# Kernel optimization log

Measured on AMD Instinct MI355X. Metric: run time of the kernel, lower is better.

## Reference

```python
"""One inference step of a hybrid diffusion / flow-matching backbone: DEPTH layers of a trunk whose token mixers run as parallel branches (multi-head latent attention, Conformer convolution module, short gated convolution, Fourier mixing) merged by per-channel sigmoid gates, followed by a SwiGLU FFN, all adaLN-modulated. The context is an un-noised prefix that passes through the same weights.

Inputs:
  x_prompt    (BATCH, SEQ, D_MODEL)          context tokens of new requests (group i)
  x_sample    (DEC_BATCH, DEC_SEQ, D_MODEL)  noisy latent grid tokens (group ii)
  cache_ckv   (DEC_BATCH, DEPTH, PAST_LEN, KV_LORA)  normalised compressed context latents per layer
  cache_krope (DEC_BATCH, DEPTH, PAST_LEN, QK_ROPE)  context decoupled rotary keys per layer (no position applied)
  c           (DEC_BATCH, D_MODEL)           conditioning vector of the latent requests
  then the learned constant c_ctx (D_MODEL,) and the per-layer weights (leading dim DEPTH).
Returns the tuple (y_prompt, y_sample, new_ckv, new_krope):
  y_prompt  (BATCH, SEQ, D_MODEL)
  y_sample  (DEC_BATCH, DEC_SEQ, D_MODEL)
  new_ckv   (BATCH, DEPTH, SEQ, KV_LORA)
  new_krope (BATCH, DEPTH, SEQ, QK_ROPE)
"""
import jax, jax.numpy as jnp
from jax import lax

D_MODEL = 1024
BATCH = 16
SEQ = 256
DEPTH = 2
DEC_BATCH = 2
DEC_SEQ = 2048
PAST_LEN = 256

GRID_W = 64
N_HEADS = 8
QK_NOPE = 64
QK_ROPE = 32
V_HEAD = 64
Q_LORA = 384
KV_LORA = 256
AXIS_ROPE = QK_ROPE // 2
ROPE_THETA = 10000.0
Q_BLOCK = 128
W_CONF = D_MODEL // 4
CONF_K = 31
W_SC = D_MODEL // 4
SC_K = 3
W_FN = D_MODEL // 4
FN_GROUPS = 4
FN_GROUP_W = W_FN // FN_GROUPS
N_BRANCH = 4
FF_HIDDEN = ((8 * D_MODEL // 3 + 255) // 256) * 256
EPS = 1e-6
OFF_QA = 0
OFF_KVA = OFF_QA + Q_LORA
OFF_CONF = OFF_KVA + KV_LORA + QK_ROPE
OFF_SC = OFF_CONF + 2 * W_CONF
OFF_FN = OFF_SC + 3 * W_SC
OFF_GATE = OFF_FN + W_FN
IN_COLS = OFF_GATE + N_BRANCH * D_MODEL


def _rmsnorm(x, g):
    xf = x.astype(jnp.float32)
    y = xf * lax.rsqrt(jnp.mean(xf * xf, axis=-1, keepdims=True) + EPS)
    return (y * g.astype(jnp.float32)).astype(x.dtype)


def _layernorm(x, g, b):
    xf = x.astype(jnp.float32)
    mu = jnp.mean(xf, axis=-1, keepdims=True)
    var = jnp.mean(jnp.square(xf - mu), axis=-1, keepdims=True)
    y = (xf - mu) * lax.rsqrt(var + EPS)
    return (y * g.astype(jnp.float32) + b.astype(jnp.float32)).astype(x.dtype)


def _dwconv(x, w):
    k = w.shape[0]
    return lax.conv_general_dilated(
        x, w[:, None, :].astype(x.dtype), window_strides=(1,),
        padding=[(k // 2, k // 2)], dimension_numbers=('NWC', 'WIO', 'NWC'),
        feature_group_count=x.shape[-1])


def _axial_rope_tables(n_tokens):
    rows = n_tokens // GRID_W
    row_pos = jnp.repeat(jnp.arange(rows, dtype=jnp.float32), GRID_W)
    col_pos = jnp.tile(jnp.arange(GRID_W, dtype=jnp.float32), rows)
    inv = ROPE_THETA ** (-jnp.arange(0, AXIS_ROPE, 2, dtype=jnp.float32) / AXIS_ROPE)
    ang_r = row_pos[:, None] * inv
    ang_c = col_pos[:, None] * inv
    return (jnp.cos(ang_r), jnp.sin(ang_r), jnp.cos(ang_c), jnp.sin(ang_c))


def _rotate(x, cos, sin):
    half = x.shape[-1] // 2
    x1, x2 = x[..., :half], x[..., half:]
    cos = cos.astype(x.dtype)
    sin = sin.astype(x.dtype)
    return jnp.concatenate([x1 * cos - x2 * sin, x2 * cos + x1 * sin], axis=-1)


def _apply_axial_rope(x, tabs):
    cr, sr, cc, sc = tabs
    shape = (x.shape[1],) + (1,) * (x.ndim - 3) + (AXIS_ROPE // 2,)
    xr = _rotate(x[..., :AXIS_ROPE], cr.reshape(shape), sr.reshape(shape))
    xc = _rotate(x[..., AXIS_ROPE:], cc.reshape(shape), sc.reshape(shape))
    return jnp.concatenate([xr, xc], axis=-1)


def _attend(q, k, v):
    b, lq, h, dqk = q.shape
    scale = dqk ** -0.5
    nb = lq // Q_BLOCK
    qb = q.reshape(b, nb, Q_BLOCK, h, dqk).transpose(1, 0, 2, 3, 4)

    def one_block(qi):
        s = jnp.einsum('bqhd,bkhd->bhqk', qi, k, preferred_element_type=jnp.float32) * scale
        p = jax.nn.softmax(s, axis=-1).astype(v.dtype)
        return jnp.einsum('bhqk,bkhd->bqhd', p, v)

    o = lax.map(one_block, qb)
    return o.transpose(1, 0, 2, 3, 4).reshape(b, lq, h, v.shape[-1])


def _mla_keys(c_kv, k_rope, w_kvb):
    b, l, _ = c_kv.shape
    kv = (c_kv @ w_kvb).reshape(b, l, N_HEADS, QK_NOPE + V_HEAD)
    k = jnp.concatenate(
        [kv[..., :QK_NOPE], jnp.broadcast_to(k_rope[:, :, None, :], (b, l, N_HEADS, QK_ROPE))], axis=-1)
    return k, kv[..., QK_NOPE:]


def _fourier(u):
    b, l, _ = u.shape
    ug = u.reshape(b, l, FN_GROUPS, FN_GROUP_W).astype(jnp.float32)
    f = jnp.fft.fft2(ug, axes=(1, 3), norm='ortho').real
    return f.reshape(b, l, W_FN).astype(u.dtype)


def _token_mixers(h, lp, rope, ctx):
    b, l, _ = h.shape
    proj = h @ lp['w_in']
    q_a = proj[..., OFF_QA:OFF_KVA]
    c_kv = _rmsnorm(proj[..., OFF_KVA:OFF_KVA + KV_LORA], lp['g_kva'])
    k_rope = proj[..., OFF_KVA + KV_LORA:OFF_CONF]
    conf_in = proj[..., OFF_CONF:OFF_SC]
    sc_in = proj[..., OFF_SC:OFF_FN]
    fn_in = proj[..., OFF_FN:OFF_GATE]
    gates = jax.nn.sigmoid(proj[..., OFF_GATE:].reshape(b, l, N_BRANCH, D_MODEL))

    q = (_rmsnorm(q_a, lp['g_qa']) @ lp['w_qb']).reshape(b, l, N_HEADS, QK_NOPE + QK_ROPE)
    q_nope, q_rope = q[..., :QK_NOPE], q[..., QK_NOPE:]
    k_rope_pos = k_rope
    if rope is not None:
        q_rope = _apply_axial_rope(q_rope, rope)
        k_rope_pos = _apply_axial_rope(k_rope, rope)
    k, v = _mla_keys(c_kv, k_rope_pos, lp['w_kvb'])
    if ctx is not None:
        k_ctx, v_ctx = _mla_keys(ctx[0], ctx[1], lp['w_kvb'])
        k = jnp.concatenate([k_ctx, k], axis=1)
        v = jnp.concatenate([v_ctx, v], axis=1)
    o = _attend(jnp.concatenate([q_nope, q_rope], axis=-1), k, v)
    y_a = o.reshape(b, l, N_HEADS * V_HEAD) @ lp['w_o_mla']

    u = conf_in[..., :W_CONF] * jax.nn.sigmoid(conf_in[..., W_CONF:])
    u = _dwconv(u, lp['w_conf_dw']) + lp['b_conf_dw']
    u = jax.nn.silu(_layernorm(u, lp['g_conf_ln'], lp['b_conf_ln']))
    y_b = u @ lp['w_conf_pw']

    gb, gc, xs = jnp.split(sc_in, 3, axis=-1)
    y_c = (gb * _dwconv(gc * xs, lp['w_sc_conv'])) @ lp['w_sc_out']

    y_d = _fourier(fn_in) @ lp['w_fn']

    merged = (gates[..., 0, :] * y_a + gates[..., 1, :] * y_b
              + gates[..., 2, :] * y_c + gates[..., 3, :] * y_d)
    return merged @ lp['w_out'], (c_kv, k_rope)


def _swiglu(h, lp):
    return (jax.nn.silu(h @ lp['w_ffn_gate']) * (h @ lp['w_ffn_up'])) @ lp['w_ffn_down']


def _block(x, mod, lp, rope, ctx):
    sh1, sc1, g1, sh2, sc2, g2 = jnp.split(mod, 6, axis=-1)
    h = _rmsnorm(x, lp['g_norm1']) * (1 + sc1) + sh1
    y, ctx_kv = _token_mixers(h, lp, rope, ctx)
    x = x + g1 * y
    h = _rmsnorm(x, lp['g_norm2']) * (1 + sc2) + sh2
    x = x + g2 * _swiglu(h, lp)
    return x, ctx_kv


def setup_inputs(seed: int = 0) -> dict:
    key = jax.random.key(seed)
    ks = iter(jax.random.split(key, 40))

    def nrm(shape, scale):
        return jax.random.normal(next(ks), shape, jnp.float32) * scale

    def gain(shape):
        return 1.0 + nrm(shape, 0.02)

    d = D_MODEL
    return {
        'x_prompt': nrm((BATCH, SEQ, d), 1.0),
        'x_sample': nrm((DEC_BATCH, DEC_SEQ, d), 1.0),
        'cache_ckv': nrm((DEC_BATCH, DEPTH, PAST_LEN, KV_LORA), 1.0),
        'cache_krope': nrm((DEC_BATCH, DEPTH, PAST_LEN, QK_ROPE), 1.0),
        'c': nrm((DEC_BATCH, d), 1.0),
        'c_ctx': nrm((d,), 1.0),
        'w_ada': nrm((DEPTH, d, 6 * d), 0.5 * d ** -0.5),
        'b_ada': nrm((DEPTH, 6 * d), 0.01),
        'g_norm1': gain((DEPTH, d)),
        'g_norm2': gain((DEPTH, d)),
        'w_in': nrm((DEPTH, d, IN_COLS), d ** -0.5),
        'g_qa': gain((DEPTH, Q_LORA)),
        'w_qb': nrm((DEPTH, Q_LORA, N_HEADS * (QK_NOPE + QK_ROPE)), Q_LORA ** -0.5),
        'g_kva': gain((DEPTH, KV_LORA)),
        'w_kvb': nrm((DEPTH, KV_LORA, N_HEADS * (QK_NOPE + V_HEAD)), KV_LORA ** -0.5),
        'w_o_mla': nrm((DEPTH, N_HEADS * V_HEAD, d), (N_HEADS * V_HEAD) ** -0.5),
        'w_conf_dw': nrm((DEPTH, CONF_K, W_CONF), CONF_K ** -0.5),
        'b_conf_dw': nrm((DEPTH, W_CONF), 0.01),
        'g_conf_ln': gain((DEPTH, W_CONF)),
        'b_conf_ln': nrm((DEPTH, W_CONF), 0.01),
        'w_conf_pw': nrm((DEPTH, W_CONF, d), W_CONF ** -0.5),
        'w_sc_conv': nrm((DEPTH, SC_K, W_SC), SC_K ** -0.5),
        'w_sc_out': nrm((DEPTH, W_SC, d), W_SC ** -0.5),
        'w_fn': nrm((DEPTH, W_FN, d), W_FN ** -0.5),
        'w_out': nrm((DEPTH, d, d), d ** -0.5),
        'w_ffn_gate': nrm((DEPTH, d, FF_HIDDEN), d ** -0.5),
        'w_ffn_up': nrm((DEPTH, d, FF_HIDDEN), d ** -0.5),
        'w_ffn_down': nrm((DEPTH, FF_HIDDEN, d), FF_HIDDEN ** -0.5),
        'g_final': gain((d,)),
    }


def reference(x_prompt, x_sample, cache_ckv, cache_krope, c, c_ctx, w_ada, b_ada,
              g_norm1, g_norm2, w_in, g_qa, w_qb, g_kva, w_kvb, w_o_mla,
              w_conf_dw, b_conf_dw, g_conf_ln, b_conf_ln, w_conf_pw,
              w_sc_conv, w_sc_out, w_fn, w_out, w_ffn_gate, w_ffn_up, w_ffn_down, g_final):
    rope = _axial_rope_tables(x_sample.shape[1])
    xp = x_prompt
    xs = x_sample
    new_ckv = []
    new_krope = []
    for l in range(DEPTH):
        lp = {
            'g_norm1': g_norm1[l], 'g_norm2': g_norm2[l], 'w_in': w_in[l],
            'g_qa': g_qa[l], 'w_qb': w_qb[l], 'g_kva': g_kva[l], 'w_kvb': w_kvb[l],
            'w_o_mla': w_o_mla[l], 'w_conf_dw': w_conf_dw[l], 'b_conf_dw': b_conf_dw[l],
            'g_conf_ln': g_conf_ln[l], 'b_conf_ln': b_conf_ln[l], 'w_conf_pw': w_conf_pw[l],
            'w_sc_conv': w_sc_conv[l], 'w_sc_out': w_sc_out[l], 'w_fn': w_fn[l],
            'w_out': w_out[l], 'w_ffn_gate': w_ffn_gate[l], 'w_ffn_up': w_ffn_up[l],
            'w_ffn_down': w_ffn_down[l],
        }
        mod_ctx = (jax.nn.silu(c_ctx) @ w_ada[l] + b_ada[l])[None, None, :]
        mod_lat = (jax.nn.silu(c) @ w_ada[l] + b_ada[l])[:, None, :]
        xp, (ckv_l, krope_l) = _block(xp, mod_ctx, lp, None, None)
        new_ckv.append(ckv_l)
        new_krope.append(krope_l)
        xs, _ = _block(xs, mod_lat, lp, rope, (cache_ckv[:, l], cache_krope[:, l]))
    y_prompt = _rmsnorm(xp, g_final)
    y_sample = _rmsnorm(xs, g_final)
    ckv_out = jnp.stack(new_ckv, axis=1)
    krope_out = jnp.stack(new_krope, axis=1)
    return (y_prompt, y_sample, ckv_out, krope_out)
```

## Files before the change

kernel.hip:

```cpp
#include <hip/hip_runtime.h>
#include <hip/hip_bf16.h>
#include <cstdio>
#include <cstdint>

#ifndef MK_N_LAUNCHES
#define MK_N_LAUNCHES 1
#endif
#ifndef PROBE_MASK
#define PROBE_MASK 0
#endif

#define LAS __attribute__((address_space(3)))
#define GAS __attribute__((address_space(1)))
typedef unsigned short bf16_t;
typedef short bf16x8 __attribute__((ext_vector_type(8)));
typedef short s16x4 __attribute__((ext_vector_type(4)));
typedef float f32x4 __attribute__((ext_vector_type(4)));
typedef float f32x2 __attribute__((ext_vector_type(2)));
typedef float f32x16 __attribute__((ext_vector_type(16)));
typedef unsigned u32x4 __attribute__((ext_vector_type(4)));
typedef unsigned u32x2 __attribute__((ext_vector_type(2)));

constexpr int D = 1024, NCTX = 4096, NLAT = 4096, MROWS = 8192, DEPTH = 2;
constexpr int SEQ = 256, DEC_SEQ = 2048, PAST = 256, NBC = 16, NBL = 2;
constexpr int NH = 8, QKN = 64, QKR = 32, VH = 64, QL = 384, KVL = 256;
constexpr int IN_COLS = 6304, FF = 2816;
constexpr int OFF_KVA = 384, OFF_KR = 640, OFF_CONF = 672, OFF_SC = 1184, OFF_FN = 1952, OFF_GATE = 2208;
constexpr int PROJ_LD = 2464;
constexpr int WIN_N = 6656;
constexpr int KVROWS = 8704;
constexpr float EPS = 1e-6f;
constexpr float QSCALE = 0.10206207261596577f * 1.4426950408889634f;

constexpr size_t al256(size_t x) { return (x + 255) & ~(size_t)255; }
constexpr size_t WS_CTL = 0, CTL_ZERO_BYTES = 65536;
constexpr size_t WS_MOD = 65536;
constexpr size_t WS_ROPE = WS_MOD + al256(2 * 3 * 6144 * 4);
constexpr size_t WS_DFTL = WS_ROPE + 4096;
constexpr size_t WS_DFTC = WS_DFTL + (size_t)2048 * 4096 * 2;
constexpr size_t WS_W = WS_DFTC + (size_t)256 * 512 * 2;
constexpr size_t W_IN = 0;
constexpr size_t W_QB = W_IN + (size_t)WIN_N * 1024 * 2;
constexpr size_t W_KVB = W_QB + (size_t)768 * 384 * 2;
constexpr size_t W_O = W_KVB + (size_t)1024 * 256 * 2;
constexpr size_t W_CPW = W_O + (size_t)1024 * 512 * 2;
constexpr size_t W_SCO = W_CPW + (size_t)1024 * 256 * 2;
constexpr size_t W_FN = W_SCO + (size_t)1024 * 256 * 2;
constexpr size_t W_OUT = W_FN + (size_t)1024 * 256 * 2;
constexpr size_t W_GU = W_OUT + (size_t)1024 * 1024 * 2;
constexpr size_t W_DN = W_GU + (size_t)5632 * 1024 * 2;
constexpr size_t W_LAYER = W_DN + (size_t)1024 * 2816 * 2;
constexpr size_t WS_XN = WS_W + 2 * W_LAYER;
constexpr size_t XN_QN = 0, XN_CKV = XN_QN + (size_t)MROWS * 384 * 2, XN_KR = XN_CKV + (size_t)KVROWS * 256 * 2, XN_UC = XN_KR + (size_t)KVROWS * 32 * 2;
static_assert(XN_UC + (size_t)MROWS * 256 * 2 <= (size_t)MROWS * 1024 * 2, "XN overlay");
constexpr size_t WS_PROJ = WS_XN + (size_t)MROWS * 1024 * 2;
constexpr size_t PJ_Q = 0, PJ_KV = PJ_Q + (size_t)MROWS * 768 * 2, PJ_O = PJ_KV + (size_t)KVROWS * 1024 * 2;
static_assert(PJ_O + (size_t)MROWS * 512 * 2 <= (size_t)MROWS * PROJ_LD * 2, "PROJ overlay");
constexpr size_t WS_GATES = WS_PROJ + (size_t)MROWS * PROJ_LD * 2;
constexpr size_t WS_SC = WS_GATES + (size_t)MROWS * 4096 * 2;
constexpr size_t WS_PQL = WS_SC + (size_t)MROWS * 256 * 2;
constexpr size_t WS_PQC = WS_PQL + (size_t)2 * 256 * 4096 * 2;
constexpr size_t WS_F = WS_PQC + (size_t)16 * 256 * 512 * 2;
constexpr size_t WS_DFTP = WS_F + (size_t)MROWS * 256 * 2;
constexpr size_t WS_END = WS_DFTP + (size_t)2 * 8 * 2048 * 256 * 4;
static_assert(WS_END <= 268435456, "workspace map exceeds 256 MiB");

constexpr int RING_BYTES = 131072, MISC_OFF = RING_BYTES, LDS_BYTES = 147456;

__device__ __forceinline__ unsigned cvt_pk_bf16(float lo, float hi) { unsigned r; asm volatile("v_cvt_pk_bf16_f32 %0, %1, %2" : "=v"(r) : "v"(lo), "v"(hi)); return r; }
__device__ __forceinline__ float bf_lo(unsigned u) { return __uint_as_float(u << 16); }
__device__ __forceinline__ float bf_hi(unsigned u) { return __uint_as_float(u & 0xffff0000u); }
__device__ __forceinline__ float bf1(bf16_t u) { return __uint_as_float((unsigned)u << 16); }
__device__ __forceinline__ bf16_t f2bf(float f) { return (bf16_t)(cvt_pk_bf16(f, 0.f) & 0xffffu); }
__device__ __forceinline__ float sigmoidf_(float x) { return __builtin_amdgcn_rcpf(1.f + __expf(-x)); }
__device__ __forceinline__ float wave_sum(float v) {
#pragma unroll
    for (int o = 1; o < 64; o <<= 1) v += __shfl_xor(v, o);
    return v;
}
#define LDS_WAIT() asm volatile("s_waitcnt lgkmcnt(0)" ::: "memory")
#define VM_WAIT() asm volatile("s_waitcnt vmcnt(0)" ::: "memory")

namespace pg8 {
constexpr int BM = 256, BK = 64, HALF = 128, HTB = HALF * BK * 2, STAGE_BYTES = 8 * HTB;
__device__ __forceinline__ int lds_byte(int r, int c) { const int st = (r >> 4) * 2 + (c >> 5), rr = r & 15, cc = c & 31, ob = rr * 64 + cc * 2; return st * 1024 + (ob ^ (((ob >> 9) & 1) << 5)); }
__device__ __forceinline__ void stage_rc(int b, int& R, int& C) { const int st = b / 1024, sb = b % 1024, swz = sb ^ (((sb >> 9) & 1) << 5); R = (st >> 1) * 16 + swz / 64; C = (st & 1) * 32 + (swz % 64) / 2; }
__device__ __forceinline__ int perm32(int rho) { const int n = rho >> 4, i = rho & 15; return 8 * (i >> 2) + 4 * n + (i & 3); }

struct Unit { int pm, pn, z; };
struct Job {
    const char* A; const char* Bt; int lda, ldb, K; long a_lo, a_hi, b_lo, b_hi;
    int nM, nN, nZ;
    int kind;
    void* o0; void* o1; const void* p0; const void* p1; int ldc; long zso; int aux;
};
enum { EK_PROJ = 0, EK_Q, EK_BF16, EK_F32, EK_MERGE, EK_RESID, EK_SWIGLU };

struct Order {
    int nM, nN, nZ, nwg, G, c;
    __device__ __forceinline__ void init(const Job& j, int G_, int c_) { nM = j.nM; nN = j.nN; nZ = j.nZ; nwg = nM * nN * nZ; G = G_; c = c_; }
    __device__ __forceinline__ bool next(int i, Unit& u) const {
        const long L = (long)i * G + c; if (L >= nwg) return false;
        if (nZ > 1) { const int per = nM * nN; u.z = (int)L / per; const int r = (int)L % per; u.pn = r / nM; u.pm = r % nM; return true; }
        constexpr int NXCD = 8, WGM = 8;
        int wgid = (int)L; { const int q = nwg / NXCD, r = nwg % NXCD, xcd = wgid % NXCD, off = wgid / NXCD; wgid = (xcd < r ? xcd * (q + 1) : r * (q + 1) + (xcd - r) * q) + off; }
        const int nig = WGM * nN, gid = wgid / nig, fm = gid * WGM, gsz = (nM - fm) < WGM ? (nM - fm) : WGM;
        u.pm = fm + ((wgid % nig) % gsz); u.pn = (wgid % nig) / gsz; u.z = 0; return true;
    }
};

__device__ __forceinline__ void epilogue(const Job& J, const f32x4 (&acc)[2][2][4][2], const Unit& u, int wr, int wc, int fr, int fq) {
    const int row0 = u.pm * BM + wr * 64 + fr;
    const int cl = wc * 32 + 8 * fq;
    if (J.kind == EK_PROJ) {
        const bool isg = u.pn >= 10;
        bf16_t* base = isg ? (bf16_t*)J.o1 : (bf16_t*)J.o0; const int ldc = isg ? 4096 : PROJ_LD;
        const int col0 = (isg ? (u.pn - 10) * BM : u.pn * BM) + cl;
#pragma unroll
        for (int ai = 0; ai < 2; ++ai)
#pragma unroll
            for (int m = 0; m < 4; ++m) { bf16_t* rowp = base + (size_t)(row0 + ai * HALF + m * 16) * ldc + col0;
#pragma unroll
                for (int bj = 0; bj < 2; ++bj) { f32x4 v0 = acc[ai][bj][m][0], v1 = acc[ai][bj][m][1];
                    if (isg) {
#pragma unroll
                        for (int e = 0; e < 4; ++e) { v0[e] = sigmoidf_(v0[e]); v1[e] = sigmoidf_(v1[e]); } }
                    u32x4 w; w.x = cvt_pk_bf16(v0[0], v0[1]); w.y = cvt_pk_bf16(v0[2], v0[3]); w.z = cvt_pk_bf16(v1[0], v1[1]); w.w = cvt_pk_bf16(v1[2], v1[3]);
                    if (isg || col0 + bj * HALF + 8 <= PROJ_LD) *(u32x4*)(rowp + bj * HALF) = w; } }
    } else if (J.kind == EK_Q) {
        bf16_t* Q = (bf16_t*)J.o0; const float* rope = (const float*)J.p0; const bool lat = u.pm >= 16;
#pragma unroll
        for (int bj = 0; bj < 2; ++bj) {
            const int G = 8 * u.pn + 4 * bj + wc; const bool isrope = lat && (G % 3 == 2);
#pragma unroll
            for (int ai = 0; ai < 2; ++ai)
#pragma unroll
                for (int m = 0; m < 4; ++m) { const int row = row0 + ai * HALF + m * 16;
                    float v[8];
#pragma unroll
                    for (int e = 0; e < 4; ++e) { v[e] = acc[ai][bj][m][0][e] * QSCALE; v[4 + e] = acc[ai][bj][m][1][e] * QSCALE; }
                    if (isrope) { const int t = (row - NCTX) & (DEC_SEQ - 1); const int pos = (fq < 2) ? (t >> 6) : (t & 63);
                        const f32x4* cs = (const f32x4*)(rope + pos * 16);
                        const f32x4 c0 = cs[0], c1 = cs[1], c2 = cs[2], c3 = cs[3];
                        const float cc[8] = {c0[0], c0[2], c1[0], c1[2], c2[0], c2[2], c3[0], c3[2]}, ss[8] = {c0[1], c0[3], c1[1], c1[3], c2[1], c2[3], c3[1], c3[3]};
#pragma unroll
                        for (int e = 0; e < 8; ++e) { const float p = __shfl_xor(v[e], 16); v[e] = (fq & 1) ? (v[e] * cc[e] + p * ss[e]) : (v[e] * cc[e] - p * ss[e]); } }
                    u32x4 w; w.x = cvt_pk_bf16(v[0], v[1]); w.y = cvt_pk_bf16(v[2], v[3]); w.z = cvt_pk_bf16(v[4], v[5]); w.w = cvt_pk_bf16(v[6], v[7]);
                    *(u32x4*)(Q + (size_t)row * 768 + u.pn * BM + bj * HALF + cl) = w; } }
    } else if (J.kind == EK_BF16) {
        bf16_t* O = (bf16_t*)J.o0 + (size_t)u.z * J.zso;
#pragma unroll
        for (int ai = 0; ai < 2; ++ai)
#pragma unroll
            for (int m = 0; m < 4; ++m) { bf16_t* rowp = O + (size_t)(row0 + ai * HALF + m * 16) * J.ldc + u.pn * BM + cl;
#pragma unroll
                for (int bj = 0; bj < 2; ++bj) { const f32x4 v0 = acc[ai][bj][m][0], v1 = acc[ai][bj][m][1];
                    u32x4 w; w.x = cvt_pk_bf16(v0[0], v0[1]); w.y = cvt_pk_bf16(v0[2], v0[3]); w.z = cvt_pk_bf16(v1[0], v1[1]); w.w = cvt_pk_bf16(v1[2], v1[3]);
                    *(u32x4*)(rowp + bj * HALF) = w; } }
    } else if (J.kind == EK_F32) {
        float* O = (float*)J.o0 + (size_t)u.z * J.zso;
#pragma unroll
        for (int ai = 0; ai < 2; ++ai)
#pragma unroll
            for (int m = 0; m < 4; ++m) { float* rowp = O + (size_t)(row0 + ai * HALF + m * 16) * J.ldc + u.pn * BM + cl;
#pragma unroll
                for (int bj = 0; bj < 2; ++bj) { *(f32x4*)(rowp + bj * HALF) = acc[ai][bj][m][0]; *(f32x4*)(rowp + bj * HALF + 4) = acc[ai][bj][m][1]; } }
    } else if (J.kind == EK_MERGE) {
        const bf16_t* gates = (const bf16_t*)J.p0 + J.aux * 1024; float* M = (float*)J.o0; bf16_t* MB = (bf16_t*)J.o1;
#pragma unroll
        for (int ai = 0; ai < 2; ++ai)
#pragma unroll
            for (int m = 0; m < 4; ++m) { const size_t row = (size_t)(row0 + ai * HALF + m * 16);
#pragma unroll
                for (int bj = 0; bj < 2; ++bj) { const int col = u.pn * BM + bj * HALF + cl;
                    const u32x4 g = *(const u32x4*)(gates + row * 4096 + col);
                    f32x4 v0 = acc[ai][bj][m][0], v1 = acc[ai][bj][m][1];
                    v0[0] *= bf_lo(g.x); v0[1] *= bf_hi(g.x); v0[2] *= bf_lo(g.y); v0[3] *= bf_hi(g.y); v1[0] *= bf_lo(g.z); v1[1] *= bf_hi(g.z); v1[2] *= bf_lo(g.w); v1[3] *= bf_hi(g.w);
                    float* mp = M + row * 1024 + col;
                    if (J.aux > 0) { v0 += *(const f32x4*)mp; v1 += *(const f32x4*)(mp + 4); }
                    if (J.aux < 3) { *(f32x4*)mp = v0; *(f32x4*)(mp + 4) = v1; }
                    else { u32x4 w; w.x = cvt_pk_bf16(v0[0], v0[1]); w.y = cvt_pk_bf16(v0[2], v0[3]); w.z = cvt_pk_bf16(v1[0], v1[1]); w.w = cvt_pk_bf16(v1[2], v1[3]); *(u32x4*)(MB + row * 1024 + col) = w; } } }
    } else if (J.kind == EK_RESID) {
        float* X = (float*)J.o0; const float* XI = (const float*)J.p1; const int mi = u.pm < 16 ? 0 : (u.pm < 24 ? 1 : 2); const float* gv = (const float*)J.p0 + mi * 6144 + J.aux;
#pragma unroll
        for (int bj = 0; bj < 2; ++bj) { const int col = u.pn * BM + bj * HALF + cl; const f32x4 g0 = *(const f32x4*)(gv + col), g1 = *(const f32x4*)(gv + col + 4);
#pragma unroll
            for (int ai = 0; ai < 2; ++ai)
#pragma unroll
                for (int m = 0; m < 4; ++m) { float* xp = X + (size_t)(row0 + ai * HALF + m * 16) * 1024 + col; const float* xi = XI + (size_t)(row0 + ai * HALF + m * 16) * 1024 + col;
                    const f32x4 a = *(const f32x4*)xi, b = *(const f32x4*)(xi + 4);
                    *(f32x4*)xp = a + g0 * acc[ai][bj][m][0]; *(f32x4*)(xp + 4) = b + g1 * acc[ai][bj][m][1]; } }
    } else {
        bf16_t* ACT = (bf16_t*)J.o0;
#pragma unroll
        for (int ai = 0; ai < 2; ++ai)
#pragma unroll
            for (int m = 0; m < 4; ++m) { f32x4 v0, v1;
#pragma unroll
                for (int e = 0; e < 4; ++e) { const float g0 = acc[ai][0][m][0][e], g1 = acc[ai][0][m][1][e]; v0[e] = g0 * sigmoidf_(g0) * acc[ai][1][m][0][e]; v1[e] = g1 * sigmoidf_(g1) * acc[ai][1][m][1][e]; }
                u32x4 w; w.x = cvt_pk_bf16(v0[0], v0[1]); w.y = cvt_pk_bf16(v0[2], v0[3]); w.z = cvt_pk_bf16(v1[0], v1[1]); w.w = cvt_pk_bf16(v1[2], v1[3]);
                *(u32x4*)(ACT + (size_t)(row0 + ai * HALF + m * 16) * FF + u.pn * HALF + cl) = w; }
    }
}

__device__ __forceinline__ void gemm_phase(LAS unsigned char* lds, const Job& g, const Order& S, const int tid) {
    const int wid = __builtin_amdgcn_readfirstlane(tid >> 6), lane = tid & 63, wr = wid >> 2, wc = wid & 3, fr = lane & 15, fq = lane >> 4;
    const int K = g.K, nt = K / BK;
    unsigned voffA[2], voffB[2];
#pragma unroll
    for (int i = 0; i < 2; ++i) { int R, C; stage_rc(tid * 16 + i * 8192, R, C); const int Rb = (R & ~31) + perm32(R & 31);
        voffA[i] = (unsigned)(R * g.lda + C) * 2u; voffB[i] = (unsigned)(Rb * g.ldb + C) * 2u; }
    const size_t kstep = (size_t)(BK * 2);
    const size_t hstepA = (size_t)HALF * g.lda * 2, hstepB = (size_t)HALF * g.ldb * 2;
    const size_t tstepA = 2 * hstepA, tstepB = 2 * hstepB;
    const unsigned ldsw = (unsigned)wid * 1024u;
    const int aoff = lds_byte(wr * 64 + fr, fq * 8), boff = lds_byte(wc * 32 + fr, fq * 8);
#define PG8_SA(b, h) (((b) * 2 + (h)) * HTB)
#define PG8_SB(b, h) ((4 + (b) * 2 + (h)) * HTB)
#define PG8_STAGE(bufoff, gbase, voff) do { _Pragma("unroll") for (int _i = 0; _i < 2; ++_i) \
        __builtin_amdgcn_global_load_lds((const unsigned*)((const char*)(gbase) + (voff)[_i]), (LAS unsigned*)(lds + (bufoff) + ldsw + _i * 8192), 16, 0, 0); } while (0)
#define PG8_LDA(dst, b, h) do { _Pragma("unroll") for (int m = 0; m < 4; ++m) _Pragma("unroll") for (int k = 0; k < 2; ++k) dst[m][k] = *(const LAS bf16x8*)(lds + PG8_SA(b, h) + aoff + m * 2048 + k * 1024); } while (0)
#define PG8_LDB(dst, b, h) do { _Pragma("unroll") for (int n = 0; n < 2; ++n) _Pragma("unroll") for (int k = 0; k < 2; ++k) dst[n][k] = *(const LAS bf16x8*)(lds + PG8_SB(b, h) + boff + n * 2048 + k * 1024); } while (0)
#define PG8_MMA(ai, bj, At, Bt) do { __builtin_amdgcn_s_setprio(1); _Pragma("unroll") for (int m = 0; m < 4; ++m) _Pragma("unroll") for (int n = 0; n < 2; ++n) _Pragma("unroll") for (int k = 0; k < 2; ++k) \
        acc[ai][bj][m][n] = __builtin_amdgcn_mfma_f32_16x16x32_bf16(Bt[n][k], At[m][k], acc[ai][bj][m][n], 0, 0, 0); __builtin_amdgcn_s_setprio(0); } while (0)
#define PG8_WAIT_V(n) asm volatile("s_waitcnt vmcnt(" #n ")" ::: "memory")
#define PG8_WAIT_L(n) asm volatile("s_waitcnt lgkmcnt(" #n ")" ::: "memory")
#define PG8_BAR __builtin_amdgcn_s_barrier()
#define PG8_SCHED __builtin_amdgcn_sched_barrier(0)
#define PG8_UA(u) (g.A + (size_t)((u).z & 7) * g.a_lo + (size_t)((u).z >> 3) * g.a_hi + (size_t)(u).pm * tstepA)
#define PG8_UB(u) (g.Bt + (size_t)((u).z & 7) * g.b_lo + (size_t)((u).z >> 3) * g.b_hi + (size_t)(u).pn * tstepB)
    Unit cur, nxt; int ui = 0;
    if (!S.next(0, cur)) return;
    f32x4 acc[2][2][4][2];
#pragma unroll
    for (int a = 0; a < 2; ++a)
#pragma unroll
        for (int b = 0; b < 2; ++b)
#pragma unroll
            for (int m = 0; m < 4; ++m)
#pragma unroll
                for (int n = 0; n < 2; ++n) acc[a][b][m][n] = (f32x4){0.f, 0.f, 0.f, 0.f};
    bf16x8 At[4][2], B0[2][2], B1[2][2];
    const char* cA = PG8_UA(cur); const char* cB = PG8_UB(cur);
    PG8_STAGE(PG8_SB(0, 0), cB, voffB); PG8_STAGE(PG8_SB(0, 1), cB + hstepB, voffB); PG8_STAGE(PG8_SA(0, 0), cA, voffA); PG8_STAGE(PG8_SA(0, 1), cA + hstepA, voffA);
    if (wr == 1) PG8_BAR;
    PG8_WAIT_V(2); PG8_BAR;
    PG8_STAGE(PG8_SB(1, 0), cB + kstep, voffB); PG8_STAGE(PG8_SA(1, 0), cA + kstep, voffA); PG8_STAGE(PG8_SB(1, 1), cB + hstepB + kstep, voffB);
    PG8_WAIT_V(6); PG8_BAR;
    for (;;) {
        const bool has_next = S.next(ui + 1, nxt);
        const char* nA = has_next ? PG8_UA(nxt) : cA; const char* nB = has_next ? PG8_UB(nxt) : cB;
        for (int t = 0; t < nt; t += 2) {
            const bool last = (t == nt - 2);
            const char* a1 = cA + (size_t)(t + 1) * kstep;
            const char* a2 = last ? nA : cA + (size_t)(t + 2) * kstep; const char* b2 = last ? nB : cB + (size_t)(t + 2) * kstep;
            const char* a3 = a2 + kstep; const char* b3 = b2 + kstep;
            PG8_LDB(B0, 0, 0); PG8_LDB(B1, 0, 1); PG8_SCHED; PG8_LDA(At, 0, 0); PG8_STAGE(PG8_SA(1, 1), a1 + hstepA, voffA);
            PG8_WAIT_V(8); PG8_WAIT_L(0); PG8_BAR; PG8_MMA(0, 0, At, B0); PG8_MMA(0, 1, At, B1); PG8_BAR; PG8_SCHED;
            PG8_LDA(At, 0, 1); PG8_STAGE(PG8_SB(0, 0), b2, voffB); PG8_STAGE(PG8_SB(0, 1), b2 + hstepB, voffB); PG8_STAGE(PG8_SA(0, 0), a2, voffA);
            PG8_WAIT_V(8); PG8_WAIT_L(0); PG8_BAR; PG8_MMA(1, 0, At, B0); PG8_MMA(1, 1, At, B1); PG8_BAR; PG8_SCHED;
            PG8_LDB(B0, 1, 0); PG8_LDB(B1, 1, 1); PG8_SCHED; PG8_LDA(At, 1, 0); PG8_STAGE(PG8_SA(0, 1), a2 + hstepA, voffA);
            PG8_WAIT_V(8); PG8_WAIT_L(0); PG8_BAR; PG8_MMA(0, 0, At, B0); PG8_MMA(0, 1, At, B1); PG8_BAR; PG8_SCHED;
            PG8_LDA(At, 1, 1); PG8_STAGE(PG8_SB(1, 0), b3, voffB); PG8_STAGE(PG8_SB(1, 1), b3 + hstepB, voffB); PG8_STAGE(PG8_SA(1, 0), a3, voffA);
            PG8_WAIT_V(8); PG8_WAIT_L(0); PG8_BAR; PG8_MMA(1, 0, At, B0); PG8_MMA(1, 1, At, B1); PG8_BAR; PG8_SCHED;
        }
        if (wr == 0) PG8_BAR;
        epilogue(g, acc, cur, wr, wc, fr, fq);
        if (!has_next) break;
#pragma unroll
        for (int a = 0; a < 2; ++a)
#pragma unroll
            for (int b = 0; b < 2; ++b)
#pragma unroll
                for (int m = 0; m < 4; ++m)
#pragma unroll
                    for (int n = 0; n < 2; ++n) acc[a][b][m][n] = (f32x4){0.f, 0.f, 0.f, 0.f};
        cur = nxt; cA = nA; cB = nB; ++ui;
        if (wr == 1) PG8_BAR;
    }
    PG8_WAIT_V(0);
    PG8_BAR;
#undef PG8_SA
#undef PG8_SB
#undef PG8_STAGE
#undef PG8_LDA
#undef PG8_LDB
#undef PG8_MMA
#undef PG8_WAIT_V
#undef PG8_WAIT_L
#undef PG8_BAR
#undef PG8_SCHED
#undef PG8_UA
#undef PG8_UB
}
}

namespace attn {
constexpr int KSLOT = 12288, VSLOT = 8192, BUFB = 2 * KSLOT + 2 * VSLOT;
constexpr int LDS_WS = 2 * BUFB;
constexpr int LDS_CM = LDS_WS + 2048;
constexpr int LDS_CL = LDS_CM + 1024;
constexpr int LDS_OST = LDS_CL + 512;
constexpr int LDS_END = LDS_OST + 8 * 4096;
static_assert(LDS_END <= RING_BYTES, "attention LDS");
__device__ __forceinline__ int crow(int r, int hi) { return (r & 3) + 8 * (r >> 2) + 4 * hi; }
__device__ __forceinline__ void glds16(const void* gsrc, unsigned lds_dst) { unsigned keep;
    asm volatile("s_mov_b32 %0, m0\n\ts_mov_b32 m0, %2\n\ts_nop 0\n\tglobal_load_lds_dwordx4 %1, off\n\ts_mov_b32 m0, %0" : "=&s"(keep) : "v"(gsrc), "s"(lds_dst) : "memory"); }
typedef __bf16 bf16x2_t __attribute__((ext_vector_type(2)));
__device__ __forceinline__ unsigned cvtpk_s(float lo, float hi) { f32x2 v = {lo, hi}; bf16x2_t b = __builtin_convertvector(v, bf16x2_t); return __builtin_bit_cast(unsigned, b); }
typedef LAS const char* lds_cptr;
typedef short v4i16_t __attribute__((ext_vector_type(4)));
__device__ __forceinline__ s16x4 vtr(lds_cptr p) { return __builtin_bit_cast(s16x4, __builtin_amdgcn_ds_read_tr16_b64_v4i16((LAS v4i16_t*)p)); }
__device__ __forceinline__ float swapmax(float m) { auto rr = __builtin_amdgcn_permlane32_swap(__float_as_uint(m), __float_as_uint(m), false, false); return fmaxf(__uint_as_float(rr[0]), __uint_as_float(rr[1])); }
__device__ __forceinline__ float swapsum(float m) { auto rr = __builtin_amdgcn_permlane32_swap(__float_as_uint(m), __float_as_uint(m), false, false); return __uint_as_float(rr[0]) + __uint_as_float(rr[1]); }

struct Tensors { const bf16_t* Q; const bf16_t* KV; const bf16_t* KR; bf16_t* O; };

__device__ __forceinline__ void dma_step(const Tensors& T, int krow0, int h, unsigned ldsbuf, int wid, int lane) {
#pragma unroll
    for (int i = 0; i < 5; ++i) {
        const int p = wid + 8 * i;
        const void* src; unsigned dst;
        if (p < 24) { const int j = p / 12, c = p % 12; const int row = krow0 + j * 64 + lane;
            src = (c < 8) ? (const void*)(T.KV + (size_t)row * 1024 + h * 128 + c * 8) : (const void*)(T.KR + (size_t)row * 32 + (c - 8) * 8);
            dst = ldsbuf + j * KSLOT + c * 1024; }
        else { const int pv = p - 24, j = pv >> 3, q = pv & 7; const int row = krow0 + j * 64 + 16 * (q & 3) + (lane >> 2);
            src = (const void*)(T.KV + (size_t)row * 1024 + h * 128 + 64 + (q >> 2) * 32 + (lane & 3) * 8);
            dst = ldsbuf + 2 * KSLOT + j * VSLOT + q * 1024; }
        glds16(src, (unsigned)__builtin_amdgcn_readfirstlane(dst));
    }
}

__device__ __forceinline__ void unit(const Tensors& T, int qrow0, int krow0, int nsteps, int h, char* shm, const int tid) {
    const int lane = tid & 63, r32 = lane & 31, hi = lane >> 5; const int wid = __builtin_amdgcn_readfirstlane(tid >> 6);
    const int qb = wid & 3, kh = wid >> 2;
    const unsigned lds0 = (unsigned)(uintptr_t)shm;
    float* wsf = (float*)(shm + LDS_WS) + wid * 64;
    dma_step(T, krow0, h, lds0, wid, lane);
    const bf16_t* Qw = T.Q + (size_t)(qrow0 + qb * 32 + r32) * 768 + h * 96 + hi * 8;
    bf16x8 qr[6];
#pragma unroll
    for (int d0 = 0; d0 < 6; ++d0) qr[d0] = *(const bf16x8*)(Qw + d0 * 16);
    float mhat = 0.f, l_reg = 0.f; f32x16 o[2]; o[0] = f32x16{}; o[1] = f32x16{}; f32x16 negm = f32x16{};
    const lds_cptr shm3 = (lds_cptr)shm;
    for (int s = 0; s < nsteps; ++s) {
        asm volatile("s_waitcnt vmcnt(0)" ::: "memory"); __builtin_amdgcn_s_barrier(); asm volatile("" ::: "memory");
        if (s + 1 < nsteps) dma_step(T, krow0 + (s + 1) * 128, h, lds0 + ((s + 1) & 1) * BUFB, wid, lane);
        const int bufo = (s & 1) * BUFB;
        const lds_cptr kp = shm3 + bufo + kh * KSLOT + hi * 1024 + r32 * 16;
        const lds_cptr vp = shm3 + bufo + 2 * KSLOT + kh * VSLOT + ((lane >> 4) & 1) * 32 + (lane & 3) * 8 + (4 * hi + ((lane & 15) >> 2)) * 64;
        f32x16 p0, p1;
#pragma unroll
        for (int d0 = 0; d0 < 6; ++d0) {
            const bf16x8 b0 = *(const LAS bf16x8*)(kp + d0 * 2048), b1 = *(const LAS bf16x8*)(kp + d0 * 2048 + 512);
            if (d0 == 0) { p0 = __builtin_amdgcn_mfma_f32_32x32x16_bf16(b0, qr[0], negm, 0, 0, 0); p1 = __builtin_amdgcn_mfma_f32_32x32x16_bf16(b1, qr[0], negm, 0, 0, 0); }
            else { p0 = __builtin_amdgcn_mfma_f32_32x32x16_bf16(b0, qr[d0], p0, 0, 0, 0); p1 = __builtin_amdgcn_mfma_f32_32x32x16_bf16(b1, qr[d0], p1, 0, 0, 0); } }
        float rm = fmaxf(p0[0], p1[0]);
#pragma unroll
        for (int r = 1; r < 16; ++r) rm = fmaxf(rm, fmaxf(p0[r], p1[r]));
        rm = swapmax(rm);
        bool resc = false;
        if (s == 0 || __any(rm > 8.0f)) {
            const float dl = (s == 0) ? rm : fmaxf(rm, 0.f); mhat += dl;
#pragma unroll
            for (int r = 0; r < 16; ++r) { p0[r] -= dl; p1[r] -= dl; negm[r] = -mhat; }
            if (s != 0) { const float f = __builtin_amdgcn_exp2f(-dl); l_reg *= f; if (hi == 0) wsf[r32] = f; resc = true; }
        }
        float sacc = 0.f;
#pragma unroll
        for (int r = 0; r < 16; ++r) { p0[r] = __builtin_amdgcn_exp2f(p0[r]); p1[r] = __builtin_amdgcn_exp2f(p1[r]); sacc += p0[r] + p1[r]; }
        l_reg += sacc;
        if (resc) { asm volatile("s_waitcnt lgkmcnt(0)" ::: "memory");
#pragma unroll
            for (int d_ = 0; d_ < 2; ++d_)
#pragma unroll
                for (int r = 0; r < 16; ++r) o[d_][r] *= wsf[crow(r, hi)]; }
        u32x4 pw[4];
        pw[0] = (u32x4){cvtpk_s(p0[0], p0[1]), cvtpk_s(p0[2], p0[3]), cvtpk_s(p0[4], p0[5]), cvtpk_s(p0[6], p0[7])};
        pw[1] = (u32x4){cvtpk_s(p0[8], p0[9]), cvtpk_s(p0[10], p0[11]), cvtpk_s(p0[12], p0[13]), cvtpk_s(p0[14], p0[15])};
        pw[2] = (u32x4){cvtpk_s(p1[0], p1[1]), cvtpk_s(p1[2], p1[3]), cvtpk_s(p1[4], p1[5]), cvtpk_s(p1[6], p1[7])};
        pw[3] = (u32x4){cvtpk_s(p1[8], p1[9]), cvtpk_s(p1[10], p1[11]), cvtpk_s(p1[12], p1[13]), cvtpk_s(p1[14], p1[15])};
#pragma unroll
        for (int d0 = 0; d0 < 2; ++d0)
#pragma unroll
            for (int ks = 0; ks < 4; ++ks) {
                const s16x4 lo = vtr(vp + d0 * 4096 + ks * 1024), hh = vtr(vp + d0 * 4096 + ks * 1024 + 512);
                const bf16x8 vf = (bf16x8){lo[0], lo[1], lo[2], lo[3], hh[0], hh[1], hh[2], hh[3]};
                o[d0] = __builtin_amdgcn_mfma_f32_32x32x16_bf16(__builtin_bit_cast(bf16x8, pw[ks]), vf, o[d0], 0, 0, 0); }
    }
    l_reg = swapsum(l_reg);
    float* cm = (float*)(shm + LDS_CM); float* cl = (float*)(shm + LDS_CL);
    if (hi == 0) cm[(kh * 4 + qb) * 32 + r32] = mhat;
    asm volatile("s_waitcnt lgkmcnt(0)" ::: "memory"); __builtin_amdgcn_s_barrier(); asm volatile("" ::: "memory");
    { const float mo = cm[((kh ^ 1) * 4 + qb) * 32 + r32]; const float ms = fmaxf(mhat, mo); const float f = __builtin_amdgcn_exp2f(mhat - ms); l_reg *= f;
      if (hi == 0) wsf[r32] = f; asm volatile("s_waitcnt lgkmcnt(0)" ::: "memory");
#pragma unroll
      for (int d_ = 0; d_ < 2; ++d_)
#pragma unroll
          for (int r = 0; r < 16; ++r) o[d_][r] *= wsf[crow(r, hi)]; }
    float* co = (float*)shm + qb * 2048;
    if (kh == 1) {
#pragma unroll
        for (int d_ = 0; d_ < 2; ++d_)
#pragma unroll
            for (int r = 0; r < 16; ++r) co[(d_ * 16 + r) * 64 + lane] = o[d_][r];
        if (hi == 0) cl[qb * 32 + r32] = l_reg;
    }
    asm volatile("s_waitcnt lgkmcnt(0)" ::: "memory"); __builtin_amdgcn_s_barrier(); asm volatile("" ::: "memory");
    if (kh == 0) {
#pragma unroll
        for (int d_ = 0; d_ < 2; ++d_)
#pragma unroll
            for (int r = 0; r < 16; ++r) o[d_][r] += co[(d_ * 16 + r) * 64 + lane];
        l_reg += cl[qb * 32 + r32];
        if (hi == 0) wsf[32 + r32] = l_reg; asm volatile("s_waitcnt lgkmcnt(0)" ::: "memory");
        float rli[16];
#pragma unroll
        for (int r = 0; r < 16; ++r) rli[r] = __builtin_amdgcn_rcpf(wsf[32 + crow(r, hi)]);
        bf16_t* stg = (bf16_t*)(shm + LDS_OST) + wid * 2048;
#pragma unroll
        for (int r = 0; r < 16; ++r) { const int orow = crow(r, hi);
#pragma unroll
            for (int d0 = 0; d0 < 2; ++d0) stg[orow * 64 + d0 * 32 + r32] = f2bf(o[d0][r] * rli[r]); }
        asm volatile("s_waitcnt lgkmcnt(0)" ::: "memory");
        bf16_t* Ow = T.O + (size_t)(qrow0 + qb * 32) * 512 + h * 64;
#pragma unroll
        for (int i = 0; i < 4; ++i) { const int row = i * 8 + (lane >> 3), ch = lane & 7; const u32x4 v = *(const u32x4*)(stg + row * 64 + ch * 8); *(u32x4*)(Ow + (size_t)row * 512 + ch * 8) = v; }
    }
    asm volatile("s_waitcnt lgkmcnt(0)" ::: "memory"); __builtin_amdgcn_s_barrier(); asm volatile("" ::: "memory");
}
}

#define XB_TMO      128
#define XB_XCNT(j)  (256  + 64 * (j))
#define XB_XSUB(j)  (1280 + 64 * (j))
#define XB_XGEN(j)  (2304 + 64 * (j))
#define XB_TOP      3328
#define XB_TOPGEN   3392
#define XCD_BAR_WORDS 3456
#define XB_SPIN_CAP (1u << 18)
__device__ __forceinline__ unsigned xb_ld(unsigned* p)              { return __hip_atomic_load(p, __ATOMIC_RELAXED, __HIP_MEMORY_SCOPE_AGENT); }
__device__ __forceinline__ unsigned xb_add(unsigned* p, unsigned v) { return __hip_atomic_fetch_add(p, v, __ATOMIC_RELAXED, __HIP_MEMORY_SCOPE_AGENT); }
__device__ __forceinline__ unsigned xb_xcc_id() { return (unsigned)__builtin_amdgcn_s_getreg((3 << 11) | 20) & 0xFu; }
#define XB_SPIN(cond, bar) do { unsigned _sp = 0; while (cond) { __builtin_amdgcn_s_sleep(1); \
    if ((++_sp & 255u) == 0u) { if (xb_ld(&(bar)[XB_TMO])) break; if (_sp > XB_SPIN_CAP) { atomicAdd(&(bar)[XB_TMO], 1u); break; } } } } while (0)
struct XcdBarrier { unsigned* bar; unsigned x; volatile LAS unsigned* st; };
__device__ __forceinline__ XcdBarrier xcd_barrier_post(unsigned* bar, volatile LAS unsigned* st) {
    XcdBarrier b; b.bar = bar; b.x = xb_xcc_id(); b.st = st;
    if (threadIdx.x == 0) (void)xb_add(&bar[XB_XCNT(b.x)], 1u);
    return b;
}
__device__ __forceinline__ void xcd_barrier_complete(unsigned* bar, unsigned x, unsigned& nloc, unsigned& nx) {
    const unsigned G = gridDim.x * gridDim.y * gridDim.z;
    unsigned sum, cnt, mine, sp = 0u;
    for (;;) {
        sum = 0u; cnt = 0u; mine = 0u;
#pragma unroll
        for (unsigned j = 0; j < 16; ++j) { const unsigned c = xb_ld(&bar[XB_XCNT(j)]); sum += c; cnt += (c > 0u) ? 1u : 0u; mine = (j == x) ? c : mine; }
        if (sum == G) break;
        __builtin_amdgcn_s_sleep(1);
        if ((++sp & 255u) == 0u) { if (xb_ld(&bar[XB_TMO])) break; if (sp > XB_SPIN_CAP) { atomicAdd(&bar[XB_TMO], 1u); break; } }
    }
    nloc = mine > 0u ? mine : 1u; nx = cnt > 0u ? cnt : 1u;
}
__device__ __forceinline__ void xcd_barrier(const XcdBarrier& b) {
    asm volatile("s_waitcnt vmcnt(0)" ::: "memory");
    __syncthreads();
    if (threadIdx.x == 0) {
        unsigned* bar = b.bar;
        __builtin_amdgcn_s_waitcnt(0);
        unsigned nloc = b.st[0], nx = b.st[1];
        if (nloc == 0u) { xcd_barrier_complete(bar, b.x, nloc, nx); b.st[0] = nloc; b.st[1] = nx; }
        const unsigned old = xb_add(&bar[XB_XSUB(b.x)], 1u);
        const unsigned gen = old / nloc;
        if (old + 1u == (gen + 1u) * nloc) {
            __builtin_amdgcn_fence(__ATOMIC_RELEASE, "agent");
            asm volatile("s_waitcnt vmcnt(0)" ::: "memory");
            const unsigned og = xb_add(&bar[XB_TOP], 1u);
            const unsigned tg = og / nx;
            if (og + 1u == (tg + 1u) * nx) xb_add(&bar[XB_TOPGEN], 1u);
            else XB_SPIN(xb_ld(&bar[XB_TOPGEN]) == tg, bar);
            __builtin_amdgcn_fence(__ATOMIC_ACQUIRE, "agent");
            xb_add(&bar[XB_XGEN(b.x)], 1u);
            asm volatile("s_waitcnt vmcnt(0)" ::: "memory");
        } else {
            XB_SPIN(xb_ld(&bar[XB_XGEN(b.x)]) == gen, bar);
            __builtin_amdgcn_fence(__ATOMIC_ACQUIRE, "agent");
            asm volatile("s_waitcnt vmcnt(0)" ::: "memory");
        }
    }
    __syncthreads();
}

struct Args { const float* in[29]; float* out; unsigned char* ws; int step_lo, step_hi; };
static_assert(sizeof(Args) == 31 * 8 + 8, "Args has no padding");

struct Ctx {
    LAS unsigned char* lds; int tid, lane, wave, G, gw, NGW, bid;
    float* out; unsigned char* ws;
};
__device__ __forceinline__ const float* ldarg(int i) { const char* kp = (const char*)__builtin_amdgcn_kernarg_segment_ptr(); asm volatile("" : "+s"(kp)); return *(const float* const*)(kp + 8 * i); }
#define INP(i) ldarg(i)

__device__ __forceinline__ void transpose_item(const float* W, int N, bf16_t* WT, int ldt, int k0, int n0, int drow0, LAS float* scr, int lane) {
    float v[32];
    const float* wp = W + (size_t)(k0 + (lane >> 5)) * N + n0 + (lane & 31);
#pragma unroll
    for (int i = 0; i < 32; ++i) v[i] = wp[(size_t)(2 * i) * N];
#pragma unroll
    for (int i = 0; i < 32; ++i) scr[(2 * i + (lane >> 5)) * 33 + (lane & 31)] = v[i];
    LDS_WAIT(); asm volatile("" ::: "memory");
    const int c = lane & 7;
#pragma unroll
    for (int j = 0; j < 4; ++j) { const int n = (lane >> 3) + 8 * j; const LAS float* s = scr + (8 * c) * 33 + n;
        u32x4 o; o.x = cvt_pk_bf16(s[0 * 33], s[1 * 33]); o.y = cvt_pk_bf16(s[2 * 33], s[3 * 33]); o.z = cvt_pk_bf16(s[4 * 33], s[5 * 33]); o.w = cvt_pk_bf16(s[6 * 33], s[7 * 33]);
        *(u32x4*)(WT + (size_t)(drow0 + n) * ldt + k0 + 8 * c) = o; }
    LDS_WAIT(); asm volatile("" ::: "memory");
}

__device__ __forceinline__ void prologue(Ctx& F) {
    unsigned char* ws = F.ws;
    LAS float* misc = (LAS float*)(F.lds + MISC_OFF + 1024);
    __syncthreads();
    if (F.tid < 64) { misc[F.tid] = __builtin_amdgcn_cosf((float)F.tid * (1.f / 64.f)); misc[64 + F.tid] = __builtin_amdgcn_sinf((float)F.tid * (1.f / 64.f)); }
    if (F.bid < 192) {
        LAS float* scv = (LAS float*)F.lds;
        LAS float* red = (LAS float*)(F.lds + 16384);
        for (int i = F.tid; i < 3072; i += 512) { const int m = i >> 10, k = i & 1023; const float v = (m == 0) ? INP(5)[k] : INP(4)[(m - 1) * 1024 + k]; scv[i] = v * sigmoidf_(v); }
        __syncthreads();
        const int l = F.bid / 96, c0 = (F.bid % 96) * 64;
        const float* w = INP(6) + (size_t)l * 1024 * 6144 + c0 + F.lane;
        float a0 = 0.f, a1 = 0.f, a2 = 0.f;
        const int kb = F.wave * 128;
#pragma unroll 16
        for (int k = 0; k < 128; ++k) { const float wv = w[(size_t)(kb + k) * 6144]; a0 += scv[kb + k] * wv; a1 += scv[1024 + kb + k] * wv; a2 += scv[2048 + kb + k] * wv; }
        red[(F.wave * 3 + 0) * 64 + F.lane] = a0; red[(F.wave * 3 + 1) * 64 + F.lane] = a1; red[(F.wave * 3 + 2) * 64 + F.lane] = a2;
        __syncthreads();
        if (F.wave < 3) { float s = INP(7)[l * 6144 + c0 + F.lane];
#pragma unroll
            for (int w8 = 0; w8 < 8; ++w8) s += red[(w8 * 3 + F.wave) * 64 + F.lane];
            ((float*)(ws + WS_MOD))[(l * 3 + F.wave) * 6144 + c0 + F.lane] = s; }
        __syncthreads();
    } else __syncthreads();
    LAS float* scr = (LAS float*)(F.lds + F.wave * 16384);
    for (int l = 0; l < DEPTH; ++l) {
        unsigned char* wl = ws + WS_W + (size_t)l * W_LAYER;
        {
            const float* W = INP(10) + (size_t)l * 1024 * IN_COLS; bf16_t* WT = (bf16_t*)(wl + W_IN); constexpr int nblk = IN_COLS / 32;
            for (int it = F.gw; it < 16 * nblk; it += F.NGW) { const int kb = it / nblk, nb = it % nblk, n0 = nb * 32;
                if (n0 >= OFF_FN && n0 < OFF_GATE) continue;
                const int dr = (n0 < OFF_FN) ? n0 : 2560 + (n0 - OFF_GATE);
                transpose_item(W, IN_COLS, WT, 1024, kb * 64, n0, dr, scr, F.lane); }
            for (int it = F.gw; it < 96 * 2; it += F.NGW) { const int r = 2464 + it / 2, h = it & 1; *(u32x4*)(WT + (size_t)r * 1024 + h * 512 + F.lane * 8) = (u32x4){0u, 0u, 0u, 0u}; }
        }
#define TR_SIMPLE(idx, KK, NN, OFF) { const float* W = INP(idx) + (size_t)l * (KK) * (NN); bf16_t* WT = (bf16_t*)(wl + (OFF)); constexpr int nblk = (NN) / 32; \
            for (int it = F.gw; it < ((KK) / 64) * nblk; it += F.NGW) { const int kb = it / nblk, nb = it % nblk; transpose_item(W, (NN), WT, (KK), kb * 64, nb * 32, nb * 32, scr, F.lane); } }
        TR_SIMPLE(12, 384, 768, W_QB)
        TR_SIMPLE(14, 256, 1024, W_KVB)
        TR_SIMPLE(15, 512, 1024, W_O)
        TR_SIMPLE(20, 256, 1024, W_CPW)
        TR_SIMPLE(22, 256, 1024, W_SCO)
        TR_SIMPLE(23, 256, 1024, W_FN)
        TR_SIMPLE(24, 1024, 1024, W_OUT)
        TR_SIMPLE(27, 2816, 1024, W_DN)
#undef TR_SIMPLE
        for (int gu = 0; gu < 2; ++gu) {
            const float* W = (gu ? INP(26) : INP(25)) + (size_t)l * 1024 * FF; bf16_t* WT = (bf16_t*)(wl + W_GU); constexpr int nblk = FF / 32;
            for (int it = F.gw; it < 16 * nblk; it += F.NGW) { const int kb = it / nblk, nb = it % nblk, n0 = nb * 32;
                transpose_item(W, FF, WT, 1024, kb * 64, n0, (n0 / 128) * 256 + gu * 128 + (n0 % 128), scr, F.lane); }
        }
        {
            const float* W = INP(10) + (size_t)l * 1024 * IN_COLS; bf16_t* WT = (bf16_t*)(wl + W_IN);
            for (int it = F.gw; it < 128; it += F.NGW) { const int kc = it >> 2, g = it & 3, k0 = kc * 32;
#pragma unroll 8
                for (int i = 0; i < 32; ++i) scr[i * 64 + F.lane] = W[(size_t)(k0 + i) * IN_COLS + OFF_FN + g * 64 + F.lane];
                LDS_WAIT(); asm volatile("" ::: "memory");
                float aP[32], aQ[32];
#pragma unroll
                for (int k = 0; k < 32; ++k) { aP[k] = 0.f; aQ[k] = 0.f; }
                for (int n4 = 0; n4 < 16; ++n4) { float c[4], sn[4];
#pragma unroll
                    for (int e = 0; e < 4; ++e) { const int ix = (F.lane * (4 * n4 + e)) & 63; c[e] = misc[ix]; sn[e] = misc[64 + ix]; }
#pragma unroll
                    for (int k = 0; k < 32; ++k) { const f32x4 w = *(const LAS f32x4*)(scr + k * 64 + 4 * n4);
                        aP[k] += w.x * c[0] + w.y * c[1] + w.z * c[2] + w.w * c[3]; aQ[k] += w.x * sn[0] + w.y * sn[1] + w.z * sn[2] + w.w * sn[3]; } }
                bf16_t* rp = WT + (size_t)(OFF_FN + g * 64 + F.lane) * 1024 + k0; bf16_t* rq = WT + (size_t)(OFF_GATE + g * 64 + F.lane) * 1024 + k0;
#pragma unroll
                for (int j = 0; j < 4; ++j) {
                    *(u32x4*)(rp + 8 * j) = (u32x4){cvt_pk_bf16(aP[8 * j] * 0.125f, aP[8 * j + 1] * 0.125f), cvt_pk_bf16(aP[8 * j + 2] * 0.125f, aP[8 * j + 3] * 0.125f), cvt_pk_bf16(aP[8 * j + 4] * 0.125f, aP[8 * j + 5] * 0.125f), cvt_pk_bf16(aP[8 * j + 6] * 0.125f, aP[8 * j + 7] * 0.125f)};
                    *(u32x4*)(rq + 8 * j) = (u32x4){cvt_pk_bf16(aQ[8 * j] * 0.125f, aQ[8 * j + 1] * 0.125f), cvt_pk_bf16(aQ[8 * j + 2] * 0.125f, aQ[8 * j + 3] * 0.125f), cvt_pk_bf16(aQ[8 * j + 4] * 0.125f, aQ[8 * j + 5] * 0.125f), cvt_pk_bf16(aQ[8 * j + 6] * 0.125f, aQ[8 * j + 7] * 0.125f)}; }
                LDS_WAIT(); asm volatile("" ::: "memory");
            }
        }
    }
    {
        bf16_t* TL = (bf16_t*)(ws + WS_DFTL); const int gt = F.gw * 64 + F.lane, NT = F.NGW * 64;
        for (int it = gt; it < 2048 * 512; it += NT) { const int k = it >> 9, c8 = (it & 511) * 8; float v[8];
#pragma unroll
            for (int e = 0; e < 8; ++e) { const int c = c8 + e, t = c & 2047; const float fr = (float)((k * t) & 2047) * (1.f / 2048.f);
                v[e] = ((c < 2048) ? __builtin_amdgcn_cosf(fr) : -__builtin_amdgcn_sinf(fr)) * 0.022097086912079608f; }
            *(u32x4*)(TL + (size_t)k * 4096 + c8) = (u32x4){cvt_pk_bf16(v[0], v[1]), cvt_pk_bf16(v[2], v[3]), cvt_pk_bf16(v[4], v[5]), cvt_pk_bf16(v[6], v[7])}; }
        bf16_t* TC = (bf16_t*)(ws + WS_DFTC);
        for (int it = gt; it < 256 * 64; it += NT) { const int k = it >> 6, c8 = (it & 63) * 8; float v[8];
#pragma unroll
            for (int e = 0; e < 8; ++e) { const int c = c8 + e, t = c & 255; const float fr = (float)((k * t) & 255) * (1.f / 256.f);
                v[e] = ((c < 256) ? __builtin_amdgcn_cosf(fr) : -__builtin_amdgcn_sinf(fr)) * 0.0625f; }
            *(u32x4*)(TC + (size_t)k * 512 + c8) = (u32x4){cvt_pk_bf16(v[0], v[1]), cvt_pk_bf16(v[2], v[3]), cvt_pk_bf16(v[4], v[5]), cvt_pk_bf16(v[6], v[7])}; }
        if (F.gw == F.NGW - 1) { float* R = (float*)(ws + WS_ROPE);
            for (int i = F.lane; i < 512; i += 64) { const int pos = i >> 3, f = i & 7; const float inv = __builtin_amdgcn_exp2f(-(float)f * 1.6609640474436813f);
                const float rev = ((float)pos * inv) * 0.15915494309189535f; R[2 * i] = __builtin_amdgcn_cosf(rev); R[2 * i + 1] = __builtin_amdgcn_sinf(rev); } }
    }
}

__device__ __forceinline__ void norm_row(const float* xrow, float* xcopy, const float* g, const float* sc, const float* sh, bf16_t* orow, int lane) {
    const f32x4* xr = (const f32x4*)xrow + lane; f32x4 v[4]; float s = 0.f;
#pragma unroll
    for (int j = 0; j < 4; ++j) { v[j] = xr[64 * j]; s += (v[j].x * v[j].x + v[j].y * v[j].y) + (v[j].z * v[j].z + v[j].w * v[j].w); }
    if (xcopy) {
#pragma unroll
        for (int j = 0; j < 4; ++j) ((f32x4*)xcopy + lane)[64 * j] = v[j]; }
    const float rstd = 1.f / sqrtf(wave_sum(s) * (1.f / D) + EPS);
#pragma unroll
    for (int j = 0; j < 4; ++j) { const int c = 4 * (64 * j + lane); const f32x4 gg = *(const f32x4*)(g + c), ss = *(const f32x4*)(sc + c), hh = *(const f32x4*)(sh + c);
        const f32x4 y = v[j] * rstd * gg * (ss + 1.f) + hh;
        *(u32x2*)(orow + c) = (u32x2){cvt_pk_bf16(y.x, y.y), cvt_pk_bf16(y.z, y.w)}; }
}
__device__ __forceinline__ int mod_of_row(int r) { return r < NCTX ? 0 : 1 + ((r - NCTX) >> 11); }
__device__ __forceinline__ int kvrow_of_row(int r) { return r < NCTX ? r : NCTX + ((r - NCTX) >> 11) * 2304 + 256 + ((r - NCTX) & 2047); }

__device__ __forceinline__ void phase_norm(Ctx& F, int l, int which  ) {
    const float* mod = (const float*)(F.ws + WS_MOD) + l * 3 * 6144; const float* g = (which ? INP(9) : INP(8)) + l * D;
    bf16_t* XN = (bf16_t*)(F.ws + WS_XN); const float* x0 = INP(0); const float* x1 = INP(1);
    for (int r = F.gw; r < MROWS; r += F.NGW) { const float* m = mod + mod_of_row(r) * 6144 + (which ? 3072 : 0);
        const bool first = (l == 0 && which == 0);
        const float* xrow = first ? (r < NCTX ? x0 + (size_t)r * D : x1 + (size_t)(r - NCTX) * D) : F.out + (size_t)r * D;
        norm_row(xrow, first ? F.out + (size_t)r * D : nullptr, g, m + 1024, m, XN + (size_t)r * D, F.lane); }
}

__device__ __forceinline__ void phase_prep(Ctx& F, int l) {
    unsigned char* ws = F.ws; const int lane = F.lane;
    const bf16_t* PROJ = (const bf16_t*)(ws + WS_PROJ);
    bf16_t* QN = (bf16_t*)(ws + WS_XN + XN_QN); bf16_t* CKV = (bf16_t*)(ws + WS_XN + XN_CKV); bf16_t* KR = (bf16_t*)(ws + WS_XN + XN_KR); bf16_t* UC = (bf16_t*)(ws + WS_XN + XN_UC);
    bf16_t* SC = (bf16_t*)(ws + WS_SC);
    float* out_ckv = F.out + (size_t)MROWS * D; float* out_kr = out_ckv + (size_t)NBC * DEPTH * SEQ * KVL;
    const float* rope = (const float*)(ws + WS_ROPE);
    {
        LAS float* ut = (LAS float*)F.lds;
        LAS float* wl = (LAS float*)(F.lds + 65536);
        const float* wdw = INP(16) + l * 31 * 256; const float* bdw = INP(17) + l * 256; const float* gln = INP(18) + l * 256; const float* bln = INP(19) + l * 256;
        __syncthreads();
        for (int i = F.tid; i < 31 * 256; i += 512) wl[i] = wdw[i];
        for (int item = F.bid; item < 256; item += F.G) {
            const int r0 = item * 32; const int s0 = r0 < NCTX ? (r0 & ~255) : NCTX + ((r0 - NCTX) & ~2047); const int s1 = s0 + (r0 < NCTX ? 256 : 2048);
            __syncthreads();
            for (int idx = F.tid; idx < 62 * 128; idx += 512) { const int rr = idx >> 7, cp = idx & 127; const int row = r0 - 15 + rr; float u0 = 0.f, u1 = 0.f;
                if (row >= s0 && row < s1) { const unsigned a = *(const unsigned*)(PROJ + (size_t)row * PROJ_LD + OFF_CONF + 2 * cp), b = *(const unsigned*)(PROJ + (size_t)row * PROJ_LD + OFF_CONF + 256 + 2 * cp);
                    u0 = bf_lo(a) * sigmoidf_(bf_lo(b)); u1 = bf_hi(a) * sigmoidf_(bf_hi(b)); }
                ut[rr * 256 + 2 * cp] = u0; ut[rr * 256 + 2 * cp + 1] = u1; }
            __syncthreads();
            float acc[4][4];
#pragma unroll
            for (int q = 0; q < 4; ++q) { const float b = bdw[lane + 64 * q];
#pragma unroll
                for (int ri = 0; ri < 4; ++ri) acc[ri][q] = b; }
            for (int j = 0; j < 31; ++j) {
#pragma unroll
                for (int q = 0; q < 4; ++q) { const float w = wl[j * 256 + lane + 64 * q];
#pragma unroll
                    for (int ri = 0; ri < 4; ++ri) acc[ri][q] += ut[(4 * F.wave + ri + j) * 256 + lane + 64 * q] * w; } }
#pragma unroll
            for (int ri = 0; ri < 4; ++ri) { const float mean = wave_sum(acc[ri][0] + acc[ri][1] + acc[ri][2] + acc[ri][3]) * (1.f / 256.f); float q2 = 0.f;
#pragma unroll
                for (int q = 0; q < 4; ++q) { const float d = acc[ri][q] - mean; q2 += d * d; }
                const float rstd = 1.f / sqrtf(wave_sum(q2) * (1.f / 256.f) + EPS);
#pragma unroll
                for (int q = 0; q < 4; ++q) { const int c = lane + 64 * q; const float y = (acc[ri][q] - mean) * rstd * gln[c] + bln[c]; UC[(size_t)(r0 + 4 * F.wave + ri) * 256 + c] = f2bf(y * sigmoidf_(y)); } }
        }
        __syncthreads();
    }
    const float* gqa = INP(11) + l * QL; const float* gkva = INP(13) + l * KVL; const float* wc3 = INP(21) + l * 3 * 256;
    for (int r = F.gw; r < MROWS; r += F.NGW) {
        const bf16_t* pr = PROJ + (size_t)r * PROJ_LD; const int mr = kvrow_of_row(r);
        {
            float v[6]; float s = 0.f;
#pragma unroll
            for (int j = 0; j < 3; ++j) { const unsigned u = *(const unsigned*)(pr + 2 * lane + 128 * j); v[2 * j] = bf_lo(u); v[2 * j + 1] = bf_hi(u); s += v[2 * j] * v[2 * j] + v[2 * j + 1] * v[2 * j + 1]; }
            const float rstd = 1.f / sqrtf(wave_sum(s) * (1.f / QL) + EPS);
#pragma unroll
            for (int j = 0; j < 3; ++j) { const int c = 2 * lane + 128 * j; *(unsigned*)(QN + (size_t)r * QL + c) = cvt_pk_bf16(v[2 * j] * rstd * gqa[c], v[2 * j + 1] * rstd * gqa[c + 1]); }
        }
        {
            const u32x2 u = *(const u32x2*)(pr + OFF_KVA + 4 * lane); f32x4 v = {bf_lo(u.x), bf_hi(u.x), bf_lo(u.y), bf_hi(u.y)};
            const float rstd = 1.f / sqrtf(wave_sum((v.x * v.x + v.y * v.y) + (v.z * v.z + v.w * v.w)) * (1.f / KVL) + EPS);
            v = v * rstd * *(const f32x4*)(gkva + 4 * lane);
            *(u32x2*)(CKV + (size_t)mr * KVL + 4 * lane) = (u32x2){cvt_pk_bf16(v.x, v.y), cvt_pk_bf16(v.z, v.w)};
            if (r < NCTX) { const int b = r >> 8, t = r & 255; *(f32x4*)(out_ckv + ((size_t)(b * DEPTH + l) * SEQ + t) * KVL + 4 * lane) = v; }
        }
        {
            const float v = bf1(pr[OFF_KR + (lane & 31)]);
            if (r < NCTX) { if (lane < 32) { const int b = r >> 8, t = r & 255; out_kr[((size_t)(b * DEPTH + l) * SEQ + t) * QKR + lane] = v; KR[(size_t)mr * QKR + lane] = f2bf(v); } }
            else { const int t = (r - NCTX) & 2047, j = lane & 31; const int pos = (j & 16) ? (t & 63) : (t >> 6); const float c = rope[(pos * 8 + (j & 7)) * 2], s = rope[(pos * 8 + (j & 7)) * 2 + 1];
                const float p = __shfl_xor(v, 8); const float o = (j & 8) ? (v * c + p * s) : (v * c - p * s);
                if (lane < 32) KR[(size_t)mr * QKR + lane] = f2bf(o); }
        }
        {
            const int s0 = r < NCTX ? (r & ~255) : NCTX + ((r - NCTX) & ~2047); const int s1 = s0 + (r < NCTX ? 256 : 2048);
            f32x4 a = {0.f, 0.f, 0.f, 0.f};
#pragma unroll
            for (int d = 0; d < 3; ++d) { const int row = r + d - 1;
                if (row >= s0 && row < s1) { const bf16_t* q = PROJ + (size_t)row * PROJ_LD + OFF_SC; const u32x2 gc = *(const u32x2*)(q + 256 + 4 * lane), xs = *(const u32x2*)(q + 512 + 4 * lane);
                    const f32x4 w = *(const f32x4*)(wc3 + d * 256 + 4 * lane);
                    a.x += w.x * bf_lo(gc.x) * bf_lo(xs.x); a.y += w.y * bf_hi(gc.x) * bf_hi(xs.x); a.z += w.z * bf_lo(gc.y) * bf_lo(xs.y); a.w += w.w * bf_hi(gc.y) * bf_hi(xs.y); } }
            const u32x2 gb = *(const u32x2*)(pr + OFF_SC + 4 * lane);
            *(u32x2*)(SC + (size_t)r * 256 + 4 * lane) = (u32x2){cvt_pk_bf16(a.x * bf_lo(gb.x), a.y * bf_hi(gb.x)), cvt_pk_bf16(a.z * bf_lo(gb.y), a.w * bf_hi(gb.y))};
        }
    }
    const float* cckv = INP(2); const float* ckr = INP(3);
    for (int i = F.gw; i < NBL * PAST; i += F.NGW) { const int b = i >> 8, p = i & 255; const int mr = NCTX + b * 2304 + p;
        const f32x4 v = *(const f32x4*)(cckv + ((size_t)(b * DEPTH + l) * PAST + p) * KVL + 4 * lane);
        *(u32x2*)(CKV + (size_t)mr * KVL + 4 * lane) = (u32x2){cvt_pk_bf16(v.x, v.y), cvt_pk_bf16(v.z, v.w)};
        if (lane < 32) KR[(size_t)mr * QKR + lane] = f2bf(ckr[((size_t)(b * DEPTH + l) * PAST + p) * QKR + lane]); }
    {
        LAS bf16_t* tl = (LAS bf16_t*)(F.lds + F.wave * 16384);
        bf16_t* PQL = (bf16_t*)(ws + WS_PQL); bf16_t* PQC = (bf16_t*)(ws + WS_PQC);
        for (int it = F.gw; it < 128 * 8; it += F.NGW) { const int rc = it >> 3, part = (it >> 2) & 1, cq = it & 3;
            const int col0 = (part ? OFF_GATE : OFF_FN) + cq * 64;
#pragma unroll 4
            for (int i = 0; i < 32; ++i) { const int t = 2 * i + (lane >> 5), c2 = lane & 31; const unsigned u = *(const unsigned*)(PROJ + (size_t)(rc * 64 + t) * PROJ_LD + col0 + 2 * c2);
                tl[(2 * c2) * 72 + t] = (bf16_t)(u & 0xffffu); tl[(2 * c2 + 1) * 72 + t] = (bf16_t)(u >> 16); }
            LDS_WAIT(); asm volatile("" ::: "memory");
            bf16_t* dst; int ldd;
            if (rc < 64) { const int b = rc >> 2, t0 = (rc & 3) * 64; dst = PQC + ((size_t)b * 256 + cq * 64) * 512 + part * 256 + t0; ldd = 512; }
            else { const int b = (rc - 64) >> 5, t0 = ((rc - 64) & 31) * 64; dst = PQL + ((size_t)b * 256 + cq * 64) * 4096 + part * 2048 + t0; ldd = 4096; }
#pragma unroll
            for (int i = 0; i < 8; ++i) { const int ch = 8 * i + (lane >> 3), t8 = (lane & 7) * 8; const u32x4 v = *(const LAS u32x4*)(tl + ch * 72 + t8); *(u32x4*)(dst + (size_t)ch * ldd + t8) = v; }
            LDS_WAIT(); asm volatile("" ::: "memory");
        }
    }
}

__device__ __forceinline__ void phase_attn(Ctx& F) {
    unsigned char* ws = F.ws;
    {
        const float* P = (const float*)(ws + WS_DFTP); bf16_t* Fo = (bf16_t*)(ws + WS_F) + (size_t)NCTX * 256;
        const int gt = F.gw * 64 + F.lane, NT = F.NGW * 64;
        for (int it = gt; it < NLAT * 64; it += NT) { const int row = it >> 6, c4 = (it & 63) * 4; const int b = row >> 11, k = row & 2047; f32x4 s = {0.f, 0.f, 0.f, 0.f};
#pragma unroll
            for (int ks = 0; ks < 8; ++ks) s += *(const f32x4*)(P + ((size_t)(b * 8 + ks) * 2048 + k) * 256 + c4);
            *(u32x2*)(Fo + (size_t)row * 256 + c4) = (u32x2){cvt_pk_bf16(s.x, s.y), cvt_pk_bf16(s.z, s.w)}; }
    }
    attn::Tensors T{(const bf16_t*)(ws + WS_PROJ + PJ_Q), (const bf16_t*)(ws + WS_PROJ + PJ_KV), (const bf16_t*)(ws + WS_XN + XN_KR), (bf16_t*)(ws + WS_PROJ + PJ_O)};
    for (int u = F.bid; u < 512; u += F.G) {
        if (u < 256) { const int b = u >> 7, h = (u >> 4) & 7, qb = u & 15;
            attn::unit(T, NCTX + b * 2048 + qb * 128, NCTX + b * 2304, 18, h, (char*)F.lds, F.tid); }
        else { const int v = u - 256; const int b = v >> 4, h = (v >> 1) & 7, qb = v & 1;
            attn::unit(T, b * 256 + qb * 128, b * 256, 2, h, (char*)F.lds, F.tid); }
    }
}

__device__ __forceinline__ void phase_final(Ctx& F) {
    const float* g = INP(28);
    for (int r = F.gw; r < MROWS; r += F.NGW) { f32x4* xr = (f32x4*)(F.out + (size_t)r * D) + F.lane; f32x4 v[4]; float s = 0.f;
#pragma unroll
        for (int j = 0; j < 4; ++j) { v[j] = xr[64 * j]; s += (v[j].x * v[j].x + v[j].y * v[j].y) + (v[j].z * v[j].z + v[j].w * v[j].w); }
        const float rstd = 1.f / sqrtf(wave_sum(s) * (1.f / D) + EPS);
#pragma unroll
        for (int j = 0; j < 4; ++j) xr[64 * j] = v[j] * rstd * *(const f32x4*)(g + 4 * (64 * j + F.lane)); }
}

constexpr int STEPS_PER_LAYER = 16, N_STEPS = 2 + DEPTH * STEPS_PER_LAYER;
__host__ __device__ constexpr bool barrier_after(int s) {
    if (s == 0) return true; if (s >= N_STEPS - 1) return false;
    const int k = (s - 1) % STEPS_PER_LAYER;
    return !(k == 3 || k == 4 || k == 5 || k == 8 || k == 9 || k == 10);
}

__global__ void __launch_bounds__(512, 2) mk_fwd(Args args) {
    extern __shared__ __attribute__((aligned(16))) unsigned char lds_raw[];
    volatile LAS unsigned* MISC = (volatile LAS unsigned*)((LAS unsigned char*)lds_raw + MISC_OFF);
    if (threadIdx.x < 64) MISC[threadIdx.x] = 0u;
    __syncthreads();
    XcdBarrier bar; bar.bar = (unsigned*)(args.ws + WS_CTL) + 1024; bar.x = 0; bar.st = nullptr;
    if (MK_N_LAUNCHES == 1) bar = xcd_barrier_post((unsigned*)(args.ws + WS_CTL) + 1024, MISC + 8);
    for (int step = args.step_lo; step < args.step_hi; ++step) {
        const int kprobe = (step == 0) ? 16 : (step == N_STEPS - 1) ? 17 : (step - 1) % STEPS_PER_LAYER;
        const int nrep = ((PROBE_MASK >> kprobe) & 1) ? 2 : 1;
      for (int rep = 0; rep < nrep; ++rep) {
        unsigned char* ws = args.ws; float* outp = args.out; int tid_ = threadIdx.x; int bid_ = blockIdx.x;
        asm volatile("" : "+s"(ws), "+s"(outp), "+v"(tid_), "+s"(bid_));
        Ctx F; F.lds = (LAS unsigned char*)lds_raw; F.tid = tid_; F.lane = F.tid & 63; F.wave = __builtin_amdgcn_readfirstlane(F.tid >> 6);
        F.G = gridDim.x; F.gw = bid_ * 8 + F.wave; F.NGW = F.G * 8; F.out = outp; F.ws = ws; F.bid = bid_;
        bool isgemm = false; pg8::Job J{};
        if (step == 0) prologue(F);
        else if (step == N_STEPS - 1) phase_final(F);
        else {
            const int l = (step - 1) / STEPS_PER_LAYER, k = (step - 1) % STEPS_PER_LAYER;
            unsigned char* wl = ws + WS_W + (size_t)l * W_LAYER;
            const float* modl = (const float*)(ws + WS_MOD) + l * 3 * 6144;
            J.nZ = 1; J.a_lo = J.a_hi = J.b_lo = J.b_hi = 0; J.zso = 0; J.aux = 0; J.ldc = 0;
            switch (k) {
            case 0: phase_norm(F, l, 0); break;
            case 1: isgemm = true; J.A = (const char*)(ws + WS_XN); J.Bt = (const char*)(wl + W_IN); J.lda = 1024; J.ldb = 1024; J.K = 1024; J.nM = 32; J.nN = 26; J.kind = pg8::EK_PROJ;
                    J.o0 = ws + WS_PROJ; J.o1 = ws + WS_GATES; break;
            case 2: phase_prep(F, l); break;
            case 3: isgemm = true; J.A = (const char*)(ws + WS_XN + XN_QN); J.Bt = (const char*)(wl + W_QB); J.lda = 384; J.ldb = 384; J.K = 384; J.nM = 32; J.nN = 3; J.kind = pg8::EK_Q;
                    J.o0 = ws + WS_PROJ + PJ_Q; J.p0 = ws + WS_ROPE; break;
            case 4: isgemm = true; J.A = (const char*)(ws + WS_XN + XN_CKV); J.Bt = (const char*)(wl + W_KVB); J.lda = 256; J.ldb = 256; J.K = 256; J.nM = 34; J.nN = 4; J.kind = pg8::EK_BF16;
                    J.o0 = ws + WS_PROJ + PJ_KV; J.ldc = 1024; break;
            case 5: isgemm = true; J.A = (const char*)(ws + WS_DFTL); J.Bt = (const char*)(ws + WS_PQL); J.lda = 4096; J.ldb = 4096; J.K = 512; J.nM = 8; J.nN = 1; J.nZ = 16; J.kind = pg8::EK_F32;
                    J.a_lo = 1024; J.a_hi = 0; J.b_lo = 1024; J.b_hi = (long)256 * 4096 * 2; J.o0 = ws + WS_DFTP; J.ldc = 256; J.zso = (long)2048 * 256; break;
            case 6: isgemm = true; J.A = (const char*)(ws + WS_DFTC); J.Bt = (const char*)(ws + WS_PQC); J.lda = 512; J.ldb = 512; J.K = 512; J.nM = 1; J.nN = 1; J.nZ = 16; J.kind = pg8::EK_BF16;
                    J.b_lo = (long)256 * 512 * 2; J.b_hi = (long)8 * 256 * 512 * 2; J.o0 = ws + WS_F; J.ldc = 256; J.zso = (long)256 * 256; break;
            case 7: phase_attn(F); break;
            case 8: isgemm = true; J.A = (const char*)(ws + WS_PROJ + PJ_O); J.Bt = (const char*)(wl + W_O); J.lda = 512; J.ldb = 512; J.K = 512; J.aux = 0; goto merge_common;
            case 9: isgemm = true; J.A = (const char*)(ws + WS_XN + XN_UC); J.Bt = (const char*)(wl + W_CPW); J.lda = 256; J.ldb = 256; J.K = 256; J.aux = 1; goto merge_common;
            case 10: isgemm = true; J.A = (const char*)(ws + WS_SC); J.Bt = (const char*)(wl + W_SCO); J.lda = 256; J.ldb = 256; J.K = 256; J.aux = 2; goto merge_common;
            case 11: isgemm = true; J.A = (const char*)(ws + WS_F); J.Bt = (const char*)(wl + W_FN); J.lda = 256; J.ldb = 256; J.K = 256; J.aux = 3;
            merge_common: J.nM = 32; J.nN = 4; J.kind = pg8::EK_MERGE; J.o0 = ws + WS_DFTP; J.o1 = ws + WS_PROJ + PJ_Q; J.p0 = ws + WS_GATES; break;
            case 12: isgemm = true; J.A = (const char*)(ws + WS_PROJ + PJ_Q); J.Bt = (const char*)(wl + W_OUT); J.lda = 1024; J.ldb = 1024; J.K = 1024; J.nM = 32; J.nN = 4; J.kind = pg8::EK_RESID;
                    J.o0 = F.out; J.p1 = F.out; J.p0 = modl; J.aux = 2048; break;
            case 13: phase_norm(F, l, 1); break;
            case 14: isgemm = true; J.A = (const char*)(ws + WS_XN); J.Bt = (const char*)(wl + W_GU); J.lda = 1024; J.ldb = 1024; J.K = 1024; J.nM = 32; J.nN = 22; J.kind = pg8::EK_SWIGLU;
                    J.o0 = ws + WS_GATES; break;
            default: isgemm = true; J.A = (const char*)(ws + WS_GATES); J.Bt = (const char*)(wl + W_DN); J.lda = FF; J.ldb = FF; J.K = FF; J.nM = 32; J.nN = 4; J.kind = pg8::EK_RESID;
                    J.o0 = F.out; J.p1 = F.out; J.p0 = modl; J.aux = 5120; break;
            }
        }
        if (PROBE_MASK != 0 && rep + 1 < nrep && J.kind == pg8::EK_RESID) J.o0 = ws + WS_DFTP;
        if (isgemm) { pg8::Order S; S.init(J, F.G, F.bid); pg8::gemm_phase(F.lds, J, S, F.tid); }
      }
        if (step + 1 < args.step_hi && barrier_after(step)) { xcd_barrier(bar); if ((PROBE_MASK >> 18) & 1) xcd_barrier(bar); }
    }
}

extern "C" void kernel_launch(void* const* d_in, const int* in_sizes, int n_in, void* d_out, int out_size, void* d_ws, size_t ws_size, hipStream_t stream) {
    static int grid = 0;
    if (grid == 0) {
        if (n_in != 29 || ws_size < WS_END) { fprintf(stderr, "kernel_launch: expected 29 inputs and >= %zu bytes of workspace; got %d, %zu\n", (size_t)WS_END, n_in, ws_size); grid = -1; return; }
        int dev = 0, cus = 0, per_cu = 0;
        if (hipGetDevice(&dev) != hipSuccess || hipDeviceGetAttribute(&cus, hipDeviceAttributeMultiprocessorCount, dev) != hipSuccess) { grid = -1; return; }
        if (hipFuncSetAttribute((const void*)mk_fwd, hipFuncAttributeMaxDynamicSharedMemorySize, LDS_BYTES) != hipSuccess) { fprintf(stderr, "kernel_launch: hipFuncSetAttribute failed\n"); grid = -1; return; }
        if (hipOccupancyMaxActiveBlocksPerMultiprocessor(&per_cu, (const void*)mk_fwd, 512, LDS_BYTES) != hipSuccess || per_cu < 1) fprintf(stderr, "kernel_launch: occupancy query reports %d\n", per_cu);
        (void)hipGetLastError();
        grid = cus;
    }
    if (grid < 0) return;
    (void)hipMemsetAsync((char*)d_ws + WS_CTL, 0, CTL_ZERO_BYTES, stream);
    Args a{};
    for (int i = 0; i < 29; ++i) a.in[i] = (const float*)d_in[i];
    a.out = (float*)d_out; a.ws = (unsigned char*)d_ws;
    if (MK_N_LAUNCHES == 1) { a.step_lo = 0; a.step_hi = N_STEPS; hipLaunchKernelGGL(mk_fwd, dim3(grid), dim3(512), LDS_BYTES, stream, a); }
    else {
        int lo = 0;
        for (int s = 0; s < N_STEPS; ++s) if (barrier_after(s) || s == N_STEPS - 1) { a.step_lo = lo; a.step_hi = s + 1; hipLaunchKernelGGL(mk_fwd, dim3(grid), dim3(512), LDS_BYTES, stream, a); lo = s + 1; }
    }
}
```

Measured before the change: 1.519 ms.

## Fuse branch output GEMMs into one concatenated-K merge GEMM and co-schedule small GEMMs

```diff
diff --git a/kernel.hip b/kernel.hip
--- a/kernel.hip
+++ b/kernel.hip
@@ -7,7 +7,7 @@
 #define MK_N_LAUNCHES 1
 #endif
 #ifndef PROBE_MASK
-#define PROBE_MASK 0
+#define PROBE_MASK 0x0
 #endif
 
 #define LAS __attribute__((address_space(3)))
@@ -42,27 +42,24 @@
 constexpr size_t W_IN = 0;
 constexpr size_t W_QB = W_IN + (size_t)WIN_N * 1024 * 2;
 constexpr size_t W_KVB = W_QB + (size_t)768 * 384 * 2;
-constexpr size_t W_O = W_KVB + (size_t)1024 * 256 * 2;
-constexpr size_t W_CPW = W_O + (size_t)1024 * 512 * 2;
-constexpr size_t W_SCO = W_CPW + (size_t)1024 * 256 * 2;
-constexpr size_t W_FN = W_SCO + (size_t)1024 * 256 * 2;
-constexpr size_t W_OUT = W_FN + (size_t)1024 * 256 * 2;
+constexpr size_t W_CAT = W_KVB + (size_t)1024 * 256 * 2;
+constexpr size_t W_OUT = W_CAT + (size_t)1024 * 1280 * 2;
 constexpr size_t W_GU = W_OUT + (size_t)1024 * 1024 * 2;
 constexpr size_t W_DN = W_GU + (size_t)5632 * 1024 * 2;
 constexpr size_t W_LAYER = W_DN + (size_t)1024 * 2816 * 2;
 constexpr size_t WS_XN = WS_W + 2 * W_LAYER;
-constexpr size_t XN_QN = 0, XN_CKV = XN_QN + (size_t)MROWS * 384 * 2, XN_KR = XN_CKV + (size_t)KVROWS * 256 * 2, XN_UC = XN_KR + (size_t)KVROWS * 32 * 2;
-static_assert(XN_UC + (size_t)MROWS * 256 * 2 <= (size_t)MROWS * 1024 * 2, "XN overlay");
+constexpr size_t XN_QN = 0, XN_CKV = XN_QN + (size_t)MROWS * 384 * 2, XN_KR = XN_CKV + (size_t)KVROWS * 256 * 2;
+static_assert(XN_KR + (size_t)KVROWS * 32 * 2 <= (size_t)MROWS * 1024 * 2, "XN overlay");
 constexpr size_t WS_PROJ = WS_XN + (size_t)MROWS * 1024 * 2;
-constexpr size_t PJ_Q = 0, PJ_KV = PJ_Q + (size_t)MROWS * 768 * 2, PJ_O = PJ_KV + (size_t)KVROWS * 1024 * 2;
-static_assert(PJ_O + (size_t)MROWS * 512 * 2 <= (size_t)MROWS * PROJ_LD * 2, "PROJ overlay");
+constexpr size_t PJ_Q = 0, PJ_KV = PJ_Q + (size_t)MROWS * 768 * 2;
+static_assert(PJ_KV + (size_t)KVROWS * 1024 * 2 <= (size_t)MROWS * PROJ_LD * 2, "PROJ overlay");
 constexpr size_t WS_GATES = WS_PROJ + (size_t)MROWS * PROJ_LD * 2;
-constexpr size_t WS_SC = WS_GATES + (size_t)MROWS * 4096 * 2;
-constexpr size_t WS_PQL = WS_SC + (size_t)MROWS * 256 * 2;
+constexpr size_t WS_ACAT = WS_GATES + (size_t)MROWS * 4096 * 2;
+constexpr int ACAT_LD = 1280, AC_UC = 512, AC_SC = 768, AC_F = 1024;
+constexpr size_t WS_PQL = WS_ACAT + (size_t)MROWS * ACAT_LD * 2;
 constexpr size_t WS_PQC = WS_PQL + (size_t)2 * 256 * 4096 * 2;
-constexpr size_t WS_F = WS_PQC + (size_t)16 * 256 * 512 * 2;
-constexpr size_t WS_DFTP = WS_F + (size_t)MROWS * 256 * 2;
-constexpr size_t WS_END = WS_DFTP + (size_t)2 * 8 * 2048 * 256 * 4;
+constexpr size_t WS_DFTP = WS_PQC + (size_t)16 * 256 * 512 * 2;
+constexpr size_t WS_END = WS_DFTP + (size_t)2 * 8 * 2048 * 256 * 2;
 static_assert(WS_END <= 268435456, "workspace map exceeds 256 MiB");
 
 constexpr int RING_BYTES = 131072, MISC_OFF = RING_BYTES, LDS_BYTES = 147456;
@@ -87,19 +84,23 @@
 __device__ __forceinline__ void stage_rc(int b, int& R, int& C) { const int st = b / 1024, sb = b % 1024, swz = sb ^ (((sb >> 9) & 1) << 5); R = (st >> 1) * 16 + swz / 64; C = (st & 1) * 32 + (swz % 64) / 2; }
 __device__ __forceinline__ int perm32(int rho) { const int n = rho >> 4, i = rho & 15; return 8 * (i >> 2) + 4 * n + (i & 3); }
 
-struct Unit { int pm, pn, z; };
+struct Unit { int pm, pn, z, koff, nt, seg; };
 struct Job {
     const char* A; const char* Bt; int lda, ldb, K; long a_lo, a_hi, b_lo, b_hi;
     int nM, nN, nZ;
     int kind;
     void* o0; void* o1; const void* p0; const void* p1; int ldc; long zso; int aux;
 };
-enum { EK_PROJ = 0, EK_Q, EK_BF16, EK_F32, EK_MERGE, EK_RESID, EK_SWIGLU };
+enum { EK_PROJ = 0, EK_Q, EK_BF16, EK_MERGE, EK_RESID, EK_SWIGLU };
 
 struct Order {
-    int nM, nN, nZ, nwg, G, c;
-    __device__ __forceinline__ void init(const Job& j, int G_, int c_) { nM = j.nM; nN = j.nN; nZ = j.nZ; nwg = nM * nN * nZ; G = G_; c = c_; }
+    int nM, nN, nZ, nwg, G, c, single, nt, chain;
+    __device__ __forceinline__ void init(const Job& j, int G_, int c_) { nM = j.nM; nN = j.nN; nZ = j.nZ; nwg = nM * nN * nZ; G = G_; c = c_; single = -1; nt = j.K / BK; chain = (j.kind == EK_MERGE); }
+    __device__ __forceinline__ void init_single(const Job& j, int unit) { nM = j.nM; nN = j.nN; nZ = j.nZ; nwg = nM * nN * nZ; G = 1; c = 0; single = unit; nt = j.K / BK; chain = 0; }
     __device__ __forceinline__ bool next(int i, Unit& u) const {
+        u.koff = 0; u.nt = nt; u.seg = -1;
+        if (single >= 0) { if (i > 0) return false; const int per = nM * nN; u.z = single / per; const int r = single % per; u.pn = r / nM; u.pm = r % nM; return true; }
+        if (chain) { u.seg = i & 3; i >>= 2; u.koff = (u.seg == 0) ? 0 : (256 + 256 * u.seg) * 2; u.nt = (u.seg == 0) ? 8 : 4; }
         const long L = (long)i * G + c; if (L >= nwg) return false;
         if (nZ > 1) { const int per = nM * nN; u.z = (int)L / per; const int r = (int)L % per; u.pn = r / nM; u.pm = r % nM; return true; }
         constexpr int NXCD = 8, WGM = 8;
@@ -157,16 +158,8 @@
                 for (int bj = 0; bj < 2; ++bj) { const f32x4 v0 = acc[ai][bj][m][0], v1 = acc[ai][bj][m][1];
                     u32x4 w; w.x = cvt_pk_bf16(v0[0], v0[1]); w.y = cvt_pk_bf16(v0[2], v0[3]); w.z = cvt_pk_bf16(v1[0], v1[1]); w.w = cvt_pk_bf16(v1[2], v1[3]);
                     *(u32x4*)(rowp + bj * HALF) = w; } }
-    } else if (J.kind == EK_F32) {
-        float* O = (float*)J.o0 + (size_t)u.z * J.zso;
-#pragma unroll
-        for (int ai = 0; ai < 2; ++ai)
-#pragma unroll
-            for (int m = 0; m < 4; ++m) { float* rowp = O + (size_t)(row0 + ai * HALF + m * 16) * J.ldc + u.pn * BM + cl;
-#pragma unroll
-                for (int bj = 0; bj < 2; ++bj) { *(f32x4*)(rowp + bj * HALF) = acc[ai][bj][m][0]; *(f32x4*)(rowp + bj * HALF + 4) = acc[ai][bj][m][1]; } }
     } else if (J.kind == EK_MERGE) {
-        const bf16_t* gates = (const bf16_t*)J.p0 + J.aux * 1024; float* M = (float*)J.o0; bf16_t* MB = (bf16_t*)J.o1;
+        const bf16_t* gates = (const bf16_t*)J.p0 + 3 * 1024; bf16_t* MB = (bf16_t*)J.o0;
 #pragma unroll
         for (int ai = 0; ai < 2; ++ai)
 #pragma unroll
@@ -176,10 +169,7 @@
                     const u32x4 g = *(const u32x4*)(gates + row * 4096 + col);
                     f32x4 v0 = acc[ai][bj][m][0], v1 = acc[ai][bj][m][1];
                     v0[0] *= bf_lo(g.x); v0[1] *= bf_hi(g.x); v0[2] *= bf_lo(g.y); v0[3] *= bf_hi(g.y); v1[0] *= bf_lo(g.z); v1[1] *= bf_hi(g.z); v1[2] *= bf_lo(g.w); v1[3] *= bf_hi(g.w);
-                    float* mp = M + row * 1024 + col;
-                    if (J.aux > 0) { v0 += *(const f32x4*)mp; v1 += *(const f32x4*)(mp + 4); }
-                    if (J.aux < 3) { *(f32x4*)mp = v0; *(f32x4*)(mp + 4) = v1; }
-                    else { u32x4 w; w.x = cvt_pk_bf16(v0[0], v0[1]); w.y = cvt_pk_bf16(v0[2], v0[3]); w.z = cvt_pk_bf16(v1[0], v1[1]); w.w = cvt_pk_bf16(v1[2], v1[3]); *(u32x4*)(MB + row * 1024 + col) = w; } } }
+                    u32x4 w; w.x = cvt_pk_bf16(v0[0], v0[1]); w.y = cvt_pk_bf16(v0[2], v0[3]); w.z = cvt_pk_bf16(v1[0], v1[1]); w.w = cvt_pk_bf16(v1[2], v1[3]); *(u32x4*)(MB + row * 1024 + col) = w; } }
     } else if (J.kind == EK_RESID) {
         float* X = (float*)J.o0; const float* XI = (const float*)J.p1; const int mi = u.pm < 16 ? 0 : (u.pm < 24 ? 1 : 2); const float* gv = (const float*)J.p0 + mi * 6144 + J.aux;
 #pragma unroll
@@ -203,9 +193,25 @@
     }
 }
 
+__device__ __forceinline__ float rdiv(float a, float b) { return a * __builtin_amdgcn_rcpf(fmaxf(b, 1e-30f)); }
+__device__ __forceinline__ void merge_hook(const Job& J, f32x4 (&acc)[2][2][4][2], const Unit& u, int br, int wr, int wc, int fr, int fq) {
+    const int row0 = u.pm * BM + wr * 64 + fr; const int cl = wc * 32 + 8 * fq;
+    const bf16_t* gates = (const bf16_t*)J.p0 + br * 1024;
+#pragma unroll
+    for (int ai = 0; ai < 2; ++ai)
+#pragma unroll
+        for (int m = 0; m < 4; ++m) { const size_t row = (size_t)(row0 + ai * HALF + m * 16);
+#pragma unroll
+            for (int bj = 0; bj < 2; ++bj) { const int col = u.pn * BM + bj * HALF + cl;
+                const u32x4 a = *(const u32x4*)(gates + row * 4096 + col), b = *(const u32x4*)(gates + row * 4096 + 1024 + col);
+                f32x4& v0 = acc[ai][bj][m][0]; f32x4& v1 = acc[ai][bj][m][1];
+                v0[0] *= rdiv(bf_lo(a.x), bf_lo(b.x)); v0[1] *= rdiv(bf_hi(a.x), bf_hi(b.x)); v0[2] *= rdiv(bf_lo(a.y), bf_lo(b.y)); v0[3] *= rdiv(bf_hi(a.y), bf_hi(b.y));
+                v1[0] *= rdiv(bf_lo(a.z), bf_lo(b.z)); v1[1] *= rdiv(bf_hi(a.z), bf_hi(b.z)); v1[2] *= rdiv(bf_lo(a.w), bf_lo(b.w)); v1[3] *= rdiv(bf_hi(a.w), bf_hi(b.w)); }
+            if (m & 1) asm volatile("" ::: "memory"); }
+}
+
 __device__ __forceinline__ void gemm_phase(LAS unsigned char* lds, const Job& g, const Order& S, const int tid) {
     const int wid = __builtin_amdgcn_readfirstlane(tid >> 6), lane = tid & 63, wr = wid >> 2, wc = wid & 3, fr = lane & 15, fq = lane >> 4;
-    const int K = g.K, nt = K / BK;
     unsigned voffA[2], voffB[2];
 #pragma unroll
     for (int i = 0; i < 2; ++i) { int R, C; stage_rc(tid * 16 + i * 8192, R, C); const int Rb = (R & ~31) + perm32(R & 31);
@@ -227,8 +233,8 @@
 #define PG8_WAIT_L(n) asm volatile("s_waitcnt lgkmcnt(" #n ")" ::: "memory")
 #define PG8_BAR __builtin_amdgcn_s_barrier()
 #define PG8_SCHED __builtin_amdgcn_sched_barrier(0)
-#define PG8_UA(u) (g.A + (size_t)((u).z & 7) * g.a_lo + (size_t)((u).z >> 3) * g.a_hi + (size_t)(u).pm * tstepA)
-#define PG8_UB(u) (g.Bt + (size_t)((u).z & 7) * g.b_lo + (size_t)((u).z >> 3) * g.b_hi + (size_t)(u).pn * tstepB)
+#define PG8_UA(u) (g.A + (size_t)((u).z & 7) * g.a_lo + (size_t)((u).z >> 3) * g.a_hi + (size_t)(u).pm * tstepA + (u).koff)
+#define PG8_UB(u) (g.Bt + (size_t)((u).z & 7) * g.b_lo + (size_t)((u).z >> 3) * g.b_hi + (size_t)(u).pn * tstepB + (u).koff)
     Unit cur, nxt; int ui = 0;
     if (!S.next(0, cur)) return;
     f32x4 acc[2][2][4][2];
@@ -250,6 +256,7 @@
     for (;;) {
         const bool has_next = S.next(ui + 1, nxt);
         const char* nA = has_next ? PG8_UA(nxt) : cA; const char* nB = has_next ? PG8_UB(nxt) : cB;
+        const int nt = cur.nt;
         for (int t = 0; t < nt; t += 2) {
             const bool last = (t == nt - 2);
             const char* a1 = cA + (size_t)(t + 1) * kstep;
@@ -265,8 +272,11 @@
             PG8_WAIT_V(8); PG8_WAIT_L(0); PG8_BAR; PG8_MMA(1, 0, At, B0); PG8_MMA(1, 1, At, B1); PG8_BAR; PG8_SCHED;
         }
         if (wr == 0) PG8_BAR;
-        epilogue(g, acc, cur, wr, wc, fr, fq);
+        const bool mid = (cur.seg >= 0 && cur.seg < 3);
+        if (mid) merge_hook(g, acc, cur, cur.seg, wr, wc, fr, fq);
+        else epilogue(g, acc, cur, wr, wc, fr, fq);
         if (!has_next) break;
+        if (!mid) {
 #pragma unroll
         for (int a = 0; a < 2; ++a)
 #pragma unroll
@@ -275,6 +285,7 @@
                 for (int m = 0; m < 4; ++m)
 #pragma unroll
                     for (int n = 0; n < 2; ++n) acc[a][b][m][n] = (f32x4){0.f, 0.f, 0.f, 0.f};
+        }
         cur = nxt; cA = nA; cB = nB; ++ui;
         if (wr == 1) PG8_BAR;
     }
@@ -423,9 +434,9 @@
 #pragma unroll
             for (int d0 = 0; d0 < 2; ++d0) stg[orow * 64 + d0 * 32 + r32] = f2bf(o[d0][r] * rli[r]); }
         asm volatile("s_waitcnt lgkmcnt(0)" ::: "memory");
-        bf16_t* Ow = T.O + (size_t)(qrow0 + qb * 32) * 512 + h * 64;
-#pragma unroll
-        for (int i = 0; i < 4; ++i) { const int row = i * 8 + (lane >> 3), ch = lane & 7; const u32x4 v = *(const u32x4*)(stg + row * 64 + ch * 8); *(u32x4*)(Ow + (size_t)row * 512 + ch * 8) = v; }
+        bf16_t* Ow = T.O + (size_t)(qrow0 + qb * 32) * ACAT_LD + h * 64;
+#pragma unroll
+        for (int i = 0; i < 4; ++i) { const int row = i * 8 + (lane >> 3), ch = lane & 7; const u32x4 v = *(const u32x4*)(stg + row * 64 + ch * 8); *(u32x4*)(Ow + (size_t)row * ACAT_LD + ch * 8) = v; }
     }
     asm volatile("s_waitcnt lgkmcnt(0)" ::: "memory"); __builtin_amdgcn_s_barrier(); asm volatile("" ::: "memory");
 }
@@ -557,10 +568,13 @@
             for (int it = F.gw; it < ((KK) / 64) * nblk; it += F.NGW) { const int kb = it / nblk, nb = it % nblk; transpose_item(W, (NN), WT, (KK), kb * 64, nb * 32, nb * 32, scr, F.lane); } }
         TR_SIMPLE(12, 384, 768, W_QB)
         TR_SIMPLE(14, 256, 1024, W_KVB)
-        TR_SIMPLE(15, 512, 1024, W_O)
-        TR_SIMPLE(20, 256, 1024, W_CPW)
-        TR_SIMPLE(22, 256, 1024, W_SCO)
-        TR_SIMPLE(23, 256, 1024, W_FN)
+#define TR_CAT(idx, KK, KOFF) { const float* W = INP(idx) + (size_t)l * (KK) * 1024; bf16_t* WT = (bf16_t*)(wl + W_CAT) + (KOFF); \
+            for (int it = F.gw; it < ((KK) / 64) * 32; it += F.NGW) { const int kb = it / 32, nb = it % 32; transpose_item(W, 1024, WT, 1280, kb * 64, nb * 32, nb * 32, scr, F.lane); } }
+        TR_CAT(15, 512, 0)
+        TR_CAT(20, 256, 512)
+        TR_CAT(22, 256, 768)
+        TR_CAT(23, 256, 1024)
+#undef TR_CAT
         TR_SIMPLE(24, 1024, 1024, W_OUT)
         TR_SIMPLE(27, 2816, 1024, W_DN)
 #undef TR_SIMPLE
@@ -640,8 +654,8 @@
 __device__ __forceinline__ void phase_prep(Ctx& F, int l) {
     unsigned char* ws = F.ws; const int lane = F.lane;
     const bf16_t* PROJ = (const bf16_t*)(ws + WS_PROJ);
-    bf16_t* QN = (bf16_t*)(ws + WS_XN + XN_QN); bf16_t* CKV = (bf16_t*)(ws + WS_XN + XN_CKV); bf16_t* KR = (bf16_t*)(ws + WS_XN + XN_KR); bf16_t* UC = (bf16_t*)(ws + WS_XN + XN_UC);
-    bf16_t* SC = (bf16_t*)(ws + WS_SC);
+    bf16_t* QN = (bf16_t*)(ws + WS_XN + XN_QN); bf16_t* CKV = (bf16_t*)(ws + WS_XN + XN_CKV); bf16_t* KR = (bf16_t*)(ws + WS_XN + XN_KR);
+    bf16_t* ACAT = (bf16_t*)(ws + WS_ACAT);
     float* out_ckv = F.out + (size_t)MROWS * D; float* out_kr = out_ckv + (size_t)NBC * DEPTH * SEQ * KVL;
     const float* rope = (const float*)(ws + WS_ROPE);
     {
@@ -674,7 +688,7 @@
                 for (int q = 0; q < 4; ++q) { const float d = acc[ri][q] - mean; q2 += d * d; }
                 const float rstd = 1.f / sqrtf(wave_sum(q2) * (1.f / 256.f) + EPS);
 #pragma unroll
-                for (int q = 0; q < 4; ++q) { const int c = lane + 64 * q; const float y = (acc[ri][q] - mean) * rstd * gln[c] + bln[c]; UC[(size_t)(r0 + 4 * F.wave + ri) * 256 + c] = f2bf(y * sigmoidf_(y)); } }
+                for (int q = 0; q < 4; ++q) { const int c = lane + 64 * q; const float y = (acc[ri][q] - mean) * rstd * gln[c] + bln[c]; ACAT[(size_t)(r0 + 4 * F.wave + ri) * ACAT_LD + AC_UC + c] = f2bf(y * sigmoidf_(y)); } }
         }
         __syncthreads();
     }
@@ -712,7 +726,7 @@
                     const f32x4 w = *(const f32x4*)(wc3 + d * 256 + 4 * lane);
                     a.x += w.x * bf_lo(gc.x) * bf_lo(xs.x); a.y += w.y * bf_hi(gc.x) * bf_hi(xs.x); a.z += w.z * bf_lo(gc.y) * bf_lo(xs.y); a.w += w.w * bf_hi(gc.y) * bf_hi(xs.y); } }
             const u32x2 gb = *(const u32x2*)(pr + OFF_SC + 4 * lane);
-            *(u32x2*)(SC + (size_t)r * 256 + 4 * lane) = (u32x2){cvt_pk_bf16(a.x * bf_lo(gb.x), a.y * bf_hi(gb.x)), cvt_pk_bf16(a.z * bf_lo(gb.y), a.w * bf_hi(gb.y))};
+            *(u32x2*)(ACAT + (size_t)r * ACAT_LD + AC_SC + 4 * lane) = (u32x2){cvt_pk_bf16(a.x * bf_lo(gb.x), a.y * bf_hi(gb.x)), cvt_pk_bf16(a.z * bf_lo(gb.y), a.w * bf_hi(gb.y))};
         }
     }
     const float* cckv = INP(2); const float* ckr = INP(3);
@@ -742,14 +756,15 @@
 __device__ __forceinline__ void phase_attn(Ctx& F) {
     unsigned char* ws = F.ws;
     {
-        const float* P = (const float*)(ws + WS_DFTP); bf16_t* Fo = (bf16_t*)(ws + WS_F) + (size_t)NCTX * 256;
+        const bf16_t* P = (const bf16_t*)(ws + WS_DFTP); bf16_t* Fo = (bf16_t*)(ws + WS_ACAT) + (size_t)NCTX * ACAT_LD + AC_F;
         const int gt = F.gw * 64 + F.lane, NT = F.NGW * 64;
-        for (int it = gt; it < NLAT * 64; it += NT) { const int row = it >> 6, c4 = (it & 63) * 4; const int b = row >> 11, k = row & 2047; f32x4 s = {0.f, 0.f, 0.f, 0.f};
-#pragma unroll
-            for (int ks = 0; ks < 8; ++ks) s += *(const f32x4*)(P + ((size_t)(b * 8 + ks) * 2048 + k) * 256 + c4);
-            *(u32x2*)(Fo + (size_t)row * 256 + c4) = (u32x2){cvt_pk_bf16(s.x, s.y), cvt_pk_bf16(s.z, s.w)}; }
-    }
-    attn::Tensors T{(const bf16_t*)(ws + WS_PROJ + PJ_Q), (const bf16_t*)(ws + WS_PROJ + PJ_KV), (const bf16_t*)(ws + WS_XN + XN_KR), (bf16_t*)(ws + WS_PROJ + PJ_O)};
+        for (int it = gt; it < NLAT * 32; it += NT) { const int row = it >> 5, c8 = (it & 31) * 8; const int b = row >> 11, k = row & 2047; float sv[8] = {0.f, 0.f, 0.f, 0.f, 0.f, 0.f, 0.f, 0.f};
+#pragma unroll
+            for (int ks = 0; ks < 8; ++ks) { const u32x4 p = *(const u32x4*)(P + ((size_t)(b * 8 + ks) * 2048 + k) * 256 + c8);
+                sv[0] += bf_lo(p.x); sv[1] += bf_hi(p.x); sv[2] += bf_lo(p.y); sv[3] += bf_hi(p.y); sv[4] += bf_lo(p.z); sv[5] += bf_hi(p.z); sv[6] += bf_lo(p.w); sv[7] += bf_hi(p.w); }
+            *(u32x4*)(Fo + (size_t)row * ACAT_LD + c8) = (u32x4){cvt_pk_bf16(sv[0], sv[1]), cvt_pk_bf16(sv[2], sv[3]), cvt_pk_bf16(sv[4], sv[5]), cvt_pk_bf16(sv[6], sv[7])}; }
+    }
+    attn::Tensors T{(const bf16_t*)(ws + WS_PROJ + PJ_Q), (const bf16_t*)(ws + WS_PROJ + PJ_KV), (const bf16_t*)(ws + WS_XN + XN_KR), (bf16_t*)(ws + WS_ACAT)};
     for (int u = F.bid; u < 512; u += F.G) {
         if (u < 256) { const int b = u >> 7, h = (u >> 4) & 7, qb = u & 15;
             attn::unit(T, NCTX + b * 2048 + qb * 128, NCTX + b * 2304, 18, h, (char*)F.lds, F.tid); }
@@ -768,12 +783,8 @@
         for (int j = 0; j < 4; ++j) xr[64 * j] = v[j] * rstd * *(const f32x4*)(g + 4 * (64 * j + F.lane)); }
 }
 
-constexpr int STEPS_PER_LAYER = 16, N_STEPS = 2 + DEPTH * STEPS_PER_LAYER;
-__host__ __device__ constexpr bool barrier_after(int s) {
-    if (s == 0) return true; if (s >= N_STEPS - 1) return false;
-    const int k = (s - 1) % STEPS_PER_LAYER;
-    return !(k == 3 || k == 4 || k == 5 || k == 8 || k == 9 || k == 10);
-}
+constexpr int STEPS_PER_LAYER = 10, N_STEPS = 2 + DEPTH * STEPS_PER_LAYER;
+__host__ __device__ constexpr bool barrier_after(int s) { return s < N_STEPS - 1; }
 
 __global__ void __launch_bounds__(512, 2) mk_fwd(Args args) {
     extern __shared__ __attribute__((aligned(16))) unsigned char lds_raw[];
@@ -790,44 +801,46 @@
         asm volatile("" : "+s"(ws), "+s"(outp), "+v"(tid_), "+s"(bid_));
         Ctx F; F.lds = (LAS unsigned char*)lds_raw; F.tid = tid_; F.lane = F.tid & 63; F.wave = __builtin_amdgcn_readfirstlane(F.tid >> 6);
         F.G = gridDim.x; F.gw = bid_ * 8 + F.wave; F.NGW = F.G * 8; F.out = outp; F.ws = ws; F.bid = bid_;
-        bool isgemm = false; pg8::Job J{};
+        int ngemm = 0;
         if (step == 0) prologue(F);
         else if (step == N_STEPS - 1) phase_final(F);
         else {
             const int l = (step - 1) / STEPS_PER_LAYER, k = (step - 1) % STEPS_PER_LAYER;
             unsigned char* wl = ws + WS_W + (size_t)l * W_LAYER;
-            const float* modl = (const float*)(ws + WS_MOD) + l * 3 * 6144;
-            J.nZ = 1; J.a_lo = J.a_hi = J.b_lo = J.b_hi = 0; J.zso = 0; J.aux = 0; J.ldc = 0;
+            const float* modl = (const float*)(ws + WS_MOD) + l * 3 * 6144; (void)modl;
             switch (k) {
             case 0: phase_norm(F, l, 0); break;
-            case 1: isgemm = true; J.A = (const char*)(ws + WS_XN); J.Bt = (const char*)(wl + W_IN); J.lda = 1024; J.ldb = 1024; J.K = 1024; J.nM = 32; J.nN = 26; J.kind = pg8::EK_PROJ;
-                    J.o0 = ws + WS_PROJ; J.o1 = ws + WS_GATES; break;
+            case 1: ngemm = 1; break;
             case 2: phase_prep(F, l); break;
-            case 3: isgemm = true; J.A = (const char*)(ws + WS_XN + XN_QN); J.Bt = (const char*)(wl + W_QB); J.lda = 384; J.ldb = 384; J.K = 384; J.nM = 32; J.nN = 3; J.kind = pg8::EK_Q;
-                    J.o0 = ws + WS_PROJ + PJ_Q; J.p0 = ws + WS_ROPE; break;
-            case 4: isgemm = true; J.A = (const char*)(ws + WS_XN + XN_CKV); J.Bt = (const char*)(wl + W_KVB); J.lda = 256; J.ldb = 256; J.K = 256; J.nM = 34; J.nN = 4; J.kind = pg8::EK_BF16;
-                    J.o0 = ws + WS_PROJ + PJ_KV; J.ldc = 1024; break;
-            case 5: isgemm = true; J.A = (const char*)(ws + WS_DFTL); J.Bt = (const char*)(ws + WS_PQL); J.lda = 4096; J.ldb = 4096; J.K = 512; J.nM = 8; J.nN = 1; J.nZ = 16; J.kind = pg8::EK_F32;
-                    J.a_lo = 1024; J.a_hi = 0; J.b_lo = 1024; J.b_hi = (long)256 * 4096 * 2; J.o0 = ws + WS_DFTP; J.ldc = 256; J.zso = (long)2048 * 256; break;
-            case 6: isgemm = true; J.A = (const char*)(ws + WS_DFTC); J.Bt = (const char*)(ws + WS_PQC); J.lda = 512; J.ldb = 512; J.K = 512; J.nM = 1; J.nN = 1; J.nZ = 16; J.kind = pg8::EK_BF16;
-                    J.b_lo = (long)256 * 512 * 2; J.b_hi = (long)8 * 256 * 512 * 2; J.o0 = ws + WS_F; J.ldc = 256; J.zso = (long)256 * 256; break;
-            case 7: phase_attn(F); break;
-            case 8: isgemm = true; J.A = (const char*)(ws + WS_PROJ + PJ_O); J.Bt = (const char*)(wl + W_O); J.lda = 512; J.ldb = 512; J.K = 512; J.aux = 0; goto merge_common;
-            case 9: isgemm = true; J.A = (const char*)(ws + WS_XN + XN_UC); J.Bt = (const char*)(wl + W_CPW); J.lda = 256; J.ldb = 256; J.K = 256; J.aux = 1; goto merge_common;
-            case 10: isgemm = true; J.A = (const char*)(ws + WS_SC); J.Bt = (const char*)(wl + W_SCO); J.lda = 256; J.ldb = 256; J.K = 256; J.aux = 2; goto merge_common;
-            case 11: isgemm = true; J.A = (const char*)(ws + WS_F); J.Bt = (const char*)(wl + W_FN); J.lda = 256; J.ldb = 256; J.K = 256; J.aux = 3;
-            merge_common: J.nM = 32; J.nN = 4; J.kind = pg8::EK_MERGE; J.o0 = ws + WS_DFTP; J.o1 = ws + WS_PROJ + PJ_Q; J.p0 = ws + WS_GATES; break;
-            case 12: isgemm = true; J.A = (const char*)(ws + WS_PROJ + PJ_Q); J.Bt = (const char*)(wl + W_OUT); J.lda = 1024; J.ldb = 1024; J.K = 1024; J.nM = 32; J.nN = 4; J.kind = pg8::EK_RESID;
-                    J.o0 = F.out; J.p1 = F.out; J.p0 = modl; J.aux = 2048; break;
-            case 13: phase_norm(F, l, 1); break;
-            case 14: isgemm = true; J.A = (const char*)(ws + WS_XN); J.Bt = (const char*)(wl + W_GU); J.lda = 1024; J.ldb = 1024; J.K = 1024; J.nM = 32; J.nN = 22; J.kind = pg8::EK_SWIGLU;
-                    J.o0 = ws + WS_GATES; break;
-            default: isgemm = true; J.A = (const char*)(ws + WS_GATES); J.Bt = (const char*)(wl + W_DN); J.lda = FF; J.ldb = FF; J.K = FF; J.nM = 32; J.nN = 4; J.kind = pg8::EK_RESID;
-                    J.o0 = F.out; J.p1 = F.out; J.p0 = modl; J.aux = 5120; break;
+            case 3: ngemm = 2; break;
+            case 4: phase_attn(F); break;
+            case 5: case 6: case 8: case 9: ngemm = 1; break;
+            default: phase_norm(F, l, 1); break;
             }
-        }
-        if (PROBE_MASK != 0 && rep + 1 < nrep && J.kind == pg8::EK_RESID) J.o0 = ws + WS_DFTP;
-        if (isgemm) { pg8::Order S; S.init(J, F.G, F.bid); pg8::gemm_phase(F.lds, J, S, F.tid); }
+            for (int r = 0; r < ngemm; ++r) {
+                { unsigned char* w2 = F.ws; float* o2 = F.out; asm volatile("" : "+s"(w2), "+s"(o2)); ws = w2; F.out = o2; wl = ws + WS_W + (size_t)l * W_LAYER; modl = (const float*)(ws + WS_MOD) + l * 3 * 6144; }
+                pg8::Job J{}; J.nZ = 1; J.a_lo = J.a_hi = J.b_lo = J.b_hi = 0; J.zso = 0; J.aux = 0; J.ldc = 0; int single = -1;
+                if (k == 1) { J.A = (const char*)(ws + WS_XN); J.Bt = (const char*)(wl + W_IN); J.lda = 1024; J.ldb = 1024; J.K = 1024; J.nM = 32; J.nN = 26; J.kind = pg8::EK_PROJ; J.o0 = ws + WS_PROJ; J.o1 = ws + WS_GATES; }
+                else if (k == 3) {
+                    const int L = F.bid + r * F.G; if (L >= 376) continue;
+                    if (L < 128) { single = L; J.A = (const char*)(ws + WS_DFTL); J.Bt = (const char*)(ws + WS_PQL); J.lda = 4096; J.ldb = 4096; J.K = 512; J.nM = 8; J.nN = 1; J.nZ = 16; J.kind = pg8::EK_BF16;
+                        J.a_lo = 1024; J.b_lo = 1024; J.b_hi = (long)256 * 4096 * 2; J.o0 = ws + WS_DFTP; J.ldc = 256; J.zso = (long)2048 * 256; }
+                    else if (L < 144) { single = L - 128; J.A = (const char*)(ws + WS_DFTC); J.Bt = (const char*)(ws + WS_PQC); J.lda = 512; J.ldb = 512; J.K = 512; J.nM = 1; J.nN = 1; J.nZ = 16; J.kind = pg8::EK_BF16;
+                        J.b_lo = (long)256 * 512 * 2; J.b_hi = (long)8 * 256 * 512 * 2; J.o0 = ws + WS_ACAT + AC_F * 2; J.ldc = ACAT_LD; J.zso = (long)256 * ACAT_LD; }
+                    else if (L < 240) { single = L - 144; J.A = (const char*)(ws + WS_XN + XN_QN); J.Bt = (const char*)(wl + W_QB); J.lda = 384; J.ldb = 384; J.K = 384; J.nM = 32; J.nN = 3; J.kind = pg8::EK_Q;
+                        J.o0 = ws + WS_PROJ + PJ_Q; J.p0 = ws + WS_ROPE; }
+                    else { single = L - 240; J.A = (const char*)(ws + WS_XN + XN_CKV); J.Bt = (const char*)(wl + W_KVB); J.lda = 256; J.ldb = 256; J.K = 256; J.nM = 34; J.nN = 4; J.kind = pg8::EK_BF16;
+                        J.o0 = ws + WS_PROJ + PJ_KV; J.ldc = 1024; }
+                }
+                else if (k == 5) { J.A = (const char*)(ws + WS_ACAT); J.Bt = (const char*)(wl + W_CAT); J.lda = 1280; J.ldb = 1280; J.K = 1280; J.nM = 32; J.nN = 4; J.kind = pg8::EK_MERGE; J.o0 = ws + WS_PROJ + PJ_Q; J.p0 = ws + WS_GATES; }
+                else if (k == 6) { J.A = (const char*)(ws + WS_PROJ + PJ_Q); J.Bt = (const char*)(wl + W_OUT); J.lda = 1024; J.ldb = 1024; J.K = 1024; J.nM = 32; J.nN = 4; J.kind = pg8::EK_RESID; J.o0 = F.out; J.p1 = F.out; J.p0 = modl; J.aux = 2048; }
+                else if (k == 8) { J.A = (const char*)(ws + WS_XN); J.Bt = (const char*)(wl + W_GU); J.lda = 1024; J.ldb = 1024; J.K = 1024; J.nM = 32; J.nN = 22; J.kind = pg8::EK_SWIGLU; J.o0 = ws + WS_GATES; }
+                else { J.A = (const char*)(ws + WS_GATES); J.Bt = (const char*)(wl + W_DN); J.lda = FF; J.ldb = FF; J.K = FF; J.nM = 32; J.nN = 4; J.kind = pg8::EK_RESID; J.o0 = F.out; J.p1 = F.out; J.p0 = modl; J.aux = 5120; }
+                if (PROBE_MASK != 0 && rep + 1 < nrep && J.kind == pg8::EK_RESID) J.o0 = ws + WS_ACAT;
+                pg8::Order S; if (single >= 0) S.init_single(J, single); else S.init(J, F.G, F.bid);
+                pg8::gemm_phase(F.lds, J, S, F.tid);
+            }
+        }
       }
         if (step + 1 < args.step_hi && barrier_after(step)) { xcd_barrier(bar); if ((PROBE_MASK >> 18) & 1) xcd_barrier(bar); }
     }
```

New measurement: 1.349 ms. -11.2%, faster.
